# Kernel optimization log

Measured on AMD Instinct MI355X. Metric: run time of the kernel, lower is better.

Reference implementation:

```python
"""One layer of a hybrid decoder trunk: parallel DSA-style sparse attention and RWKV-7 time-mixing branches with a Griffin-style gated merge, then a SwiGLU FFN, a Gemma-3n-style per-layer embedding, and a final RMSNorm.

Inputs:
  x         (BATCH, SEQ, D_MODEL) float32  residual stream
  p         (DEPTH, BATCH, SEQ, D_PLE) float32  per-layer input embeddings
  positions (BATCH, SEQ) int32  rotary positions
  plus all learned parameters, each stacked with a leading DEPTH axis.
Output: (BATCH, SEQ, D_MODEL).
"""
import jax, jax.numpy as jnp
from jax import lax

D_MODEL = 4096
BATCH = 2
SEQ = 8192
DEPTH = 1

N_HEADS_A = 16
HEAD_DIM_A = 128
N_KV_A = 4
D_A = N_HEADS_A * HEAD_DIM_A
KV_DIM = N_KV_A * HEAD_DIM_A
N_HEADS_IDX = 16
HEAD_DIM_IDX = 128
D_IDX_Q = N_HEADS_IDX * HEAD_DIM_IDX
TOPK_MAX = 256
Q_BLOCK = 128
ROPE_THETA = 10000.0
HEAD_DIM_B = 64
D_B = 2048
N_HEADS_B = D_B // HEAD_DIM_B
LORA_DECAY = 96
LORA_A = 96
LORA_GATE = 256
GN_EPS = 64e-5
IN_SIZES = (D_A, KV_DIM, KV_DIM, D_IDX_Q, HEAD_DIM_IDX, N_HEADS_IDX, D_B, D_B, D_B)
D_IN = D_A + 2 * KV_DIM + D_IDX_Q + HEAD_DIM_IDX + N_HEADS_IDX + 3 * D_B
D_FF = ((8 * D_MODEL // 3 + 255) // 256) * 256
D_PLE = 256
RMS_EPS = 1e-6


def _rms(x):
    x32 = x.astype(jnp.float32)
    return (x32 * lax.rsqrt(jnp.mean(x32 * x32, axis=-1, keepdims=True) + RMS_EPS)).astype(x.dtype)


def rmsnorm(x, g):
    return _rms(x) * g


def rope(t, positions):
    d = t.shape[-1]
    inv_freq = ROPE_THETA ** (-jnp.arange(0, d, 2, dtype=jnp.float32) / d)
    ang = positions.astype(jnp.float32)[..., None] * inv_freq
    cos = jnp.cos(ang)[:, :, None, :].astype(t.dtype)
    sin = jnp.sin(ang)[:, :, None, :].astype(t.dtype)
    t1, t2 = t[..., : d // 2], t[..., d // 2:]
    return jnp.concatenate([t1 * cos - t2 * sin, t1 * sin + t2 * cos], axis=-1)


def token_shift(t):
    return jnp.pad(t, ((0, 0), (1, 0), (0, 0)))[:, :-1]


def split_in(proj):
    outs, start = [], 0
    for size in IN_SIZES:
        outs.append(proj[..., start:start + size])
        start += size
    return outs


def dsa_attention(q, k, v, q_idx, k_idx, w_idx):
    """q: (B,S,H,hd); k,v: (B,S,G,hd); q_idx: (B,S,HI,dI); k_idx: (B,S,dI); w_idx: (B,S,HI).
    Indexer I[t,s] = sum_h w[t,h] relu(q_idx[t,h].k_idx[s]); each query keeps top-k causal keys,
    gathers them and runs softmax attention over the gathered set only. Returns (B,S,D_A)."""
    B, S = q.shape[0], q.shape[1]
    topk = min(TOPK_MAX, S // 4)
    nb = S // Q_BLOCK
    key_pos = jnp.arange(S)

    def to_blocks(t):
        return jnp.moveaxis(t.reshape((B, nb, Q_BLOCK) + t.shape[2:]), 1, 0)

    def one_block(args):
        blk, q_blk, qi_blk, wi_blk = args
        q_pos = blk * Q_BLOCK + jnp.arange(Q_BLOCK)
        causal = key_pos[None, :] <= q_pos[:, None]
        logits = jnp.einsum('bqhd,bsd->bqhs', qi_blk, k_idx) * (HEAD_DIM_IDX ** -0.5)
        score = jnp.einsum('bqh,bqhs->bqs', wi_blk, jax.nn.relu(logits)).astype(jnp.float32)
        score = jnp.where(causal[None], score, -jnp.inf)
        _, idx = lax.top_k(score, topk)
        k_sel = jax.vmap(lambda kk, ii: kk[ii])(k, idx)
        v_sel = jax.vmap(lambda vv, ii: vv[ii])(v, idx)
        qg = q_blk.reshape(B, Q_BLOCK, N_KV_A, N_HEADS_A // N_KV_A, HEAD_DIM_A)
        s = jnp.einsum('bqgnd,bqkgd->bqgnk', qg, k_sel).astype(jnp.float32) * (HEAD_DIM_A ** -0.5)
        valid = idx <= q_pos[None, :, None]
        s = jnp.where(valid[:, :, None, None, :], s, -jnp.inf)
        prob = jax.nn.softmax(s, axis=-1).astype(v.dtype)
        o = jnp.einsum('bqgnk,bqkgd->bqgnd', prob, v_sel)
        return o.reshape(B, Q_BLOCK, D_A)

    out = lax.map(one_block, (jnp.arange(nb), to_blocks(q), to_blocks(q_idx), to_blocks(w_idx)))
    return jnp.moveaxis(out, 0, 1).reshape(B, S, D_A)


def rwkv7_time_mix(xn, r, k, v, mu_rkv, mu_wag, w0, w1, w2, a0, a1, a2, g1, g2,
                   k_k, k_a, r_k, ln_w, ln_b):
    """RWKV-7 time mixing. xn: (B,S,D); r,k,v: (B,S,D_B) from the combined projection. Returns (B,S,D_B)."""
    B, S, _ = xn.shape
    dt = xn.dtype
    r = r + (token_shift(r) - r) * mu_rkv[0]
    k = k + (token_shift(k) - k) * mu_rkv[1]
    v = v + (token_shift(v) - v) * mu_rkv[2]
    xx = token_shift(xn) - xn
    xw = xn + xx * mu_wag[0]
    xa = xn + xx * mu_wag[1]
    xg = xn + xx * mu_wag[2]
    w = -jax.nn.softplus(-(w0 + jnp.tanh(xw @ w1) @ w2)) - 0.5
    decay = jnp.exp(-jnp.exp(w.astype(jnp.float32)))
    a = jax.nn.sigmoid(a0 + (xa @ a1) @ a2)
    g = jax.nn.sigmoid(xg @ g1) @ g2
    kk = (k * k_k).astype(jnp.float32).reshape(B, S, N_HEADS_B, HEAD_DIM_B)
    kk = kk / jnp.maximum(jnp.linalg.norm(kk, axis=-1, keepdims=True), 1e-12)
    k = k * (1.0 + (a - 1.0) * k_a)

    def heads(t):
        return jnp.moveaxis(t.astype(jnp.float32).reshape(B, S, N_HEADS_B, HEAD_DIM_B), 1, 0)

    a_h = a.astype(jnp.float32).reshape(B, S, N_HEADS_B, HEAD_DIM_B)
    xs = (heads(r), heads(decay), heads(k), heads(v),
          jnp.moveaxis(-kk, 1, 0), jnp.moveaxis(kk * a_h, 1, 0))

    def step(state, inp):
        r_t, w_t, k_t, v_t, a_t, b_t = inp
        sa = jnp.einsum('bhij,bhj->bhi', state, a_t)
        state = (state * w_t[:, :, None, :] + sa[..., None] * b_t[:, :, None, :]
                 + v_t[..., None] * k_t[:, :, None, :])
        return state, jnp.einsum('bhij,bhj->bhi', state, r_t)

    state0 = jnp.zeros((B, N_HEADS_B, HEAD_DIM_B, HEAD_DIM_B), jnp.float32)
    _, y = lax.scan(step, state0, xs)
    y = jnp.moveaxis(y, 0, 1)
    mu = jnp.mean(y, axis=-1, keepdims=True)
    var = jnp.mean(jnp.square(y - mu), axis=-1, keepdims=True)
    y = ((y - mu) * lax.rsqrt(var + GN_EPS)).reshape(B, S, D_B).astype(dt) * ln_w + ln_b
    rh = r.reshape(B, S, N_HEADS_B, HEAD_DIM_B)
    kh = k.reshape(B, S, N_HEADS_B, HEAD_DIM_B)
    vh = v.reshape(B, S, N_HEADS_B, HEAD_DIM_B)
    bonus = jnp.sum(rh * kh * r_k, axis=-1, keepdims=True) * vh
    return (y + bonus.reshape(B, S, D_B)) * g


def setup_inputs(seed: int = 0) -> dict:
    key = jax.random.key(seed)
    ks = jax.random.split(key, 40)
    L, D = DEPTH, D_MODEL

    def nrm(k, shape, scale):
        return jax.random.normal(k, shape, jnp.float32) * scale

    def uni(k, shape):
        return jax.random.uniform(k, shape, jnp.float32)

    return {
        "x": nrm(ks[0], (BATCH, SEQ, D), 1.0),
        "p": nrm(ks[1], (L, BATCH, SEQ, D_PLE), 1.0),
        "positions": jnp.broadcast_to(jnp.arange(SEQ, dtype=jnp.int32), (BATCH, SEQ)),
        "norm_mix": 1.0 + nrm(ks[2], (L, D), 0.02),
        "w_in": nrm(ks[3], (L, D, D_IN), D ** -0.5),
        "mu_rkv": uni(ks[4], (L, 3, D_B)),
        "mu_wag": uni(ks[5], (L, 3, D)),
        "w0": nrm(ks[6], (L, D_B), 0.5),
        "w1": nrm(ks[7], (L, D, LORA_DECAY), D ** -0.5),
        "w2": nrm(ks[8], (L, LORA_DECAY, D_B), 0.1 * LORA_DECAY ** -0.5),
        "a0": nrm(ks[9], (L, D_B), 0.1),
        "a1": nrm(ks[10], (L, D, LORA_A), D ** -0.5),
        "a2": nrm(ks[11], (L, LORA_A, D_B), 0.1 * LORA_A ** -0.5),
        "g1": nrm(ks[12], (L, D, LORA_GATE), D ** -0.5),
        "g2": nrm(ks[13], (L, LORA_GATE, D_B), LORA_GATE ** -0.5),
        "k_k": 0.85 + nrm(ks[14], (L, D_B), 0.02),
        "k_a": 1.0 + nrm(ks[15], (L, D_B), 0.02),
        "r_k": nrm(ks[16], (L, N_HEADS_B, HEAD_DIM_B), 0.05),
        "ln_w": 1.0 + nrm(ks[17], (L, D_B), 0.02),
        "ln_b": nrm(ks[18], (L, D_B), 0.02),
        "w_pa": nrm(ks[19], (L, D_A, D), D_A ** -0.5),
        "w_pb": nrm(ks[20], (L, D_B, D), D_B ** -0.5),
        "w_gate": nrm(ks[21], (L, D, 2 * D), D ** -0.5),
        "b_gate": nrm(ks[22], (L, 2 * D), 0.02),
        "w_o": nrm(ks[23], (L, D, D), D ** -0.5),
        "norm_ffn": 1.0 + nrm(ks[24], (L, D), 0.02),
        "w_ffn1": nrm(ks[25], (L, D, D_FF), D ** -0.5),
        "w_ffn3": nrm(ks[26], (L, D, D_FF), D ** -0.5),
        "w_ffn2": nrm(ks[27], (L, D_FF, D), D_FF ** -0.5),
        "w_ple_gate": nrm(ks[28], (L, D, D), D ** -0.5),
        "w_ple": nrm(ks[29], (L, D_PLE, D), D_PLE ** -0.5),
        "norm_final": 1.0 + nrm(ks[30], (D,), 0.02),
    }


def reference(x, p, positions, norm_mix, w_in, mu_rkv, mu_wag, w0, w1, w2, a0, a1, a2,
              g1, g2, k_k, k_a, r_k, ln_w, ln_b, w_pa, w_pb, w_gate, b_gate, w_o,
              norm_ffn, w_ffn1, w_ffn3, w_ffn2, w_ple_gate, w_ple, norm_final):
    B, S, _ = x.shape
    h = x
    for i in range(DEPTH):
        xn = rmsnorm(h, norm_mix[i])
        q, k, v, qi, ki, wi, rb, kb, vb = split_in(xn @ w_in[i])
        q = rope(q.reshape(B, S, N_HEADS_A, HEAD_DIM_A), positions)
        k = rope(k.reshape(B, S, N_KV_A, HEAD_DIM_A), positions)
        v = v.reshape(B, S, N_KV_A, HEAD_DIM_A)
        qi = rope(qi.reshape(B, S, N_HEADS_IDX, HEAD_DIM_IDX), positions)
        ki = rope(ki[:, :, None, :], positions)[:, :, 0, :]
        wi = wi * (N_HEADS_IDX ** -0.5)
        y_a = dsa_attention(q, k, v, qi, ki, wi) @ w_pa[i]
        y_b = rwkv7_time_mix(xn, rb, kb, vb, mu_rkv[i], mu_wag[i], w0[i], w1[i], w2[i],
                             a0[i], a1[i], a2[i], g1[i], g2[i], k_k[i], k_a[i], r_k[i],
                             ln_w[i], ln_b[i]) @ w_pb[i]
        gates = jax.nn.sigmoid(xn @ w_gate[i] + b_gate[i])
        g_a, g_b = gates[..., :D_MODEL], gates[..., D_MODEL:]
        h = h + (g_a * y_a + g_b * y_b) @ w_o[i]
        xf = rmsnorm(h, norm_ffn[i])
        h = h + (jax.nn.silu(xf @ w_ffn1[i]) * (xf @ w_ffn3[i])) @ w_ffn2[i]
        h = h + jax.nn.sigmoid(_rms(h) @ w_ple_gate[i]) * (p[i] @ w_ple[i])
    return rmsnorm(h, norm_final)
```

## Files before the change

kernel.hip:

```cpp
#include <hip/hip_runtime.h>
#include <cstdio>
#include <cstdint>
__device__ __forceinline__ int lane_opaque() { int l; asm volatile("v_mbcnt_lo_u32_b32 %0, -1, 0\n\tv_mbcnt_hi_u32_b32 %0, -1, %0" : "=v"(l)); return l; }

namespace pg8 {
#define PG8_LAS __attribute__((address_space(3)))
typedef unsigned short bf16_t;
typedef short bf16x8 __attribute__((ext_vector_type(8)));
typedef float f32x4 __attribute__((ext_vector_type(4)));
typedef unsigned u32x4 __attribute__((ext_vector_type(4)));
constexpr int BM = 256, BK = 64, HALF = 128, HTB = HALF * BK * 2  , STAGE_BYTES = 8 * HTB, NXCD = 8, WGM = 8;

__host__ __device__ __forceinline__ int lds_byte(int r, int c) { const int st = (r >> 4) * 2 + (c >> 5), rr = r & 15, cc = c & 31, ob = rr * 64 + cc * 2; return st * 1024 + (ob ^ (((ob >> 9) & 1) << 5)); }
__host__ __device__ __forceinline__ void stage_rc(int b, int& R, int& C) { const int st = b / 1024, sb = b % 1024, swz = sb ^ (((sb >> 9) & 1) << 5); R = (st >> 1) * 16 + swz / 64; C = (st & 1) * 32 + (swz % 64) / 2; }
__host__ __device__ __forceinline__ int perm32(int rho) { const int n = rho >> 4, i = rho & 15; return 8 * (i >> 2) + 4 * n + (i & 3); }

struct Unit { int pm, pn; };
struct Gemm { const bf16_t* A; const bf16_t* Bt; int M, N, K; };

struct StaticOrder {
    int nM, nN, nwg, G, c;
    __host__ __device__ void init(int M, int N, int G_, int c_) { nM = M / BM; nN = N / BM; nwg = nM * nN; G = G_; c = c_; }
    __host__ __device__ bool next(int i, Unit& u) const {
        const long L = (long)i * G + c; if (L >= nwg) return false;
        int wgid = (int)L; { const int q = nwg / NXCD, r = nwg % NXCD, xcd = wgid % NXCD, off = wgid / NXCD; wgid = (xcd < r ? xcd * (q + 1) : r * (q + 1) + (xcd - r) * q) + off; }
        const int nig = WGM * nN, gid = wgid / nig, fm = gid * WGM, gsz = (nM - fm) < WGM ? (nM - fm) : WGM;
        u.pm = fm + ((wgid % nig) % gsz); u.pn = (wgid % nig) / gsz; return true;
    }
    __device__ __forceinline__ void a_ready(const Unit&) const {}
    __device__ __forceinline__ void done(const Unit&) const {}
};
__device__ __forceinline__ unsigned cvt_pk_bf16(float lo, float hi) { unsigned r; asm volatile("v_cvt_pk_bf16_f32 %0, %1, %2" : "=v"(r) : "v"(lo), "v"(hi)); return r; }
template <class Epi, class Sched, bool ALIGN_EPI = false, bool SP2 = false>
__device__ __forceinline__ void gemm_phase(PG8_LAS unsigned char* lds, const Gemm g, const Sched& S, const Epi& E, const int wid) {
    const int lane = lane_opaque(), tid = wid * 64 + lane, wr = wid >> 2, wc = wid & 3, fr = lane & 15, fq = lane >> 4;
    const int K = g.K, nt = K / BK;
    unsigned voffA[2], voffB[2];
#pragma unroll
    for (int i = 0; i < 2; ++i) { int R, C; stage_rc(tid * 16 + i * 8192, R, C); const int Rb = Epi::PERM ? ((R & ~31) + perm32(R & 31)) : R;
        voffA[i] = (unsigned)(R * K + C) * 2u; voffB[i] = (unsigned)(Rb * K + C) * 2u; }
    const size_t kstep = (size_t)(BK * 2);
    const size_t hstep = (size_t)HALF * K * 2;
    const size_t tstep = 2 * hstep;
    const unsigned ldsw = (unsigned)wid * 1024u;
    const int aoff = lds_byte(wr * 64 + fr, fq * 8), boff = lds_byte(wc * 32 + fr, fq * 8);
#define PG8_SA(b, h) (((b) * 2 + (h)) * HTB)
#define PG8_SB(b, h) ((4 + (b) * 2 + (h)) * HTB)
#define PG8_STAGE(bufoff, gbase, voff) do { _Pragma("unroll") for (int _i = 0; _i < 2; ++_i) \
        __builtin_amdgcn_global_load_lds((const unsigned*)((const char*)(gbase) + (voff)[_i]), (PG8_LAS unsigned*)(lds + (bufoff) + ldsw + _i * 8192), 16, 0, 0); } while (0)
#define PG8_LDA(dst, b, h) do { _Pragma("unroll") for (int m = 0; m < 4; ++m) _Pragma("unroll") for (int k = 0; k < 2; ++k) dst[m][k] = *(const PG8_LAS bf16x8*)(lds + PG8_SA(b, h) + aoff + m * 2048 + k * 1024); } while (0)
#define PG8_LDB(dst, b, h) do { _Pragma("unroll") for (int n = 0; n < 2; ++n) _Pragma("unroll") for (int k = 0; k < 2; ++k) dst[n][k] = *(const PG8_LAS bf16x8*)(lds + PG8_SB(b, h) + boff + n * 2048 + k * 1024); } while (0)
#define PG8_MMA(ai, bj, At, Bt) do { __builtin_amdgcn_s_setprio(1); _Pragma("unroll") for (int m = 0; m < 4; ++m) _Pragma("unroll") for (int n = 0; n < 2; ++n) _Pragma("unroll") for (int k = 0; k < 2; ++k) \
        acc[ai][bj][m][n] = __builtin_amdgcn_mfma_f32_16x16x32_bf16(Bt[n][k], At[m][k], acc[ai][bj][m][n], 0, 0, 0); __builtin_amdgcn_s_setprio(0); } while (0)
#define PG8_WAIT_V(n) asm volatile("s_waitcnt vmcnt(" #n ")" ::: "memory")
#define PG8_WAIT_L(n) asm volatile("s_waitcnt lgkmcnt(" #n ")" ::: "memory")
#define PG8_BAR __builtin_amdgcn_s_barrier()
#define PG8_SCHED __builtin_amdgcn_sched_barrier(0)
    Unit cur, nxt; int ui = 0;
    if (!S.next(0, cur)) return;
    f32x4 acc[2][2][4][2];
#pragma unroll
    for (int a = 0; a < 2; ++a)
#pragma unroll
        for (int b = 0; b < 2; ++b)
#pragma unroll
            for (int m = 0; m < 4; ++m)
#pragma unroll
                for (int n = 0; n < 2; ++n) acc[a][b][m][n] = (f32x4){0.f, 0.f, 0.f, 0.f};
    bf16x8 At[4][2], B0[2][2], B1[2][2];
    const char* cA = (const char*)g.A + (size_t)cur.pm * tstep; const char* cB = (const char*)g.Bt + (size_t)cur.pn * tstep;
    S.a_ready(cur);
    if constexpr (SP2) {
        PG8_STAGE(PG8_SB(0, 0), cB, voffB); PG8_STAGE(PG8_SB(0, 1), cB + hstep, voffB); PG8_STAGE(PG8_SA(0, 0), cA, voffA); PG8_STAGE(PG8_SA(0, 1), cA + hstep, voffA);
        if (wr == 1) PG8_BAR;
        PG8_WAIT_V(2); PG8_BAR;
        PG8_STAGE(PG8_SB(1, 0), cB + kstep, voffB); PG8_STAGE(PG8_SA(1, 0), cA + kstep, voffA); PG8_STAGE(PG8_SB(1, 1), cB + hstep + kstep, voffB);
        PG8_WAIT_V(6); PG8_BAR;
    } else {
        PG8_STAGE(PG8_SB(0, 0), cB, voffB); PG8_STAGE(PG8_SA(0, 0), cA, voffA); PG8_STAGE(PG8_SB(0, 1), cB + hstep, voffB); PG8_STAGE(PG8_SA(0, 1), cA + hstep, voffA);
        if (wr == 1) PG8_BAR;
        PG8_WAIT_V(4); PG8_BAR;
        PG8_STAGE(PG8_SB(1, 0), cB + kstep, voffB); PG8_STAGE(PG8_SA(1, 0), cA + kstep, voffA); PG8_STAGE(PG8_SB(1, 1), cB + hstep + kstep, voffB);
        PG8_WAIT_V(6); PG8_BAR;
    }
    for (;;) {
        const bool has_next = S.next(ui + 1, nxt);
        const char* nA = has_next ? (const char*)g.A + (size_t)nxt.pm * tstep : cA; const char* nB = has_next ? (const char*)g.Bt + (size_t)nxt.pn * tstep : cB;
        for (int t = 0; t < nt; t += 2) {
            const bool last = (t == nt - 2);
            const char* a1 = cA + (size_t)(t + 1) * kstep;
            const char* a2 = last ? nA : cA + (size_t)(t + 2) * kstep; const char* b2 = last ? nB : cB + (size_t)(t + 2) * kstep;
            const char* a3 = a2 + kstep; const char* b3 = b2 + kstep;
            if (last && has_next) S.a_ready(nxt);
            if constexpr (SP2) {
            PG8_LDB(B0, 0, 0); PG8_LDB(B1, 0, 1); PG8_SCHED; PG8_LDA(At, 0, 0); PG8_STAGE(PG8_SA(1, 1), a1 + hstep, voffA);
            PG8_WAIT_V(8); PG8_WAIT_L(0); PG8_BAR; PG8_MMA(0, 0, At, B0); PG8_MMA(0, 1, At, B1); PG8_BAR; PG8_SCHED;
            PG8_LDA(At, 0, 1); PG8_STAGE(PG8_SB(0, 0), b2, voffB); PG8_STAGE(PG8_SB(0, 1), b2 + hstep, voffB); PG8_STAGE(PG8_SA(0, 0), a2, voffA);
            PG8_WAIT_V(8); PG8_WAIT_L(0); PG8_BAR; PG8_MMA(1, 0, At, B0); PG8_MMA(1, 1, At, B1); PG8_BAR; PG8_SCHED;
            PG8_LDB(B0, 1, 0); PG8_LDB(B1, 1, 1); PG8_SCHED; PG8_LDA(At, 1, 0); PG8_STAGE(PG8_SA(0, 1), a2 + hstep, voffA);
            PG8_WAIT_V(8); PG8_WAIT_L(0); PG8_BAR; PG8_MMA(0, 0, At, B0); PG8_MMA(0, 1, At, B1); PG8_BAR; PG8_SCHED;
            PG8_LDA(At, 1, 1); PG8_STAGE(PG8_SB(1, 0), b3, voffB); PG8_STAGE(PG8_SB(1, 1), b3 + hstep, voffB); PG8_STAGE(PG8_SA(1, 0), a3, voffA);
            PG8_WAIT_V(8); PG8_WAIT_L(0); PG8_BAR; PG8_MMA(1, 0, At, B0); PG8_MMA(1, 1, At, B1); PG8_BAR; PG8_SCHED;
            } else {
            PG8_LDB(B0, 0, 0); PG8_SCHED; PG8_LDA(At, 0, 0); PG8_STAGE(PG8_SA(1, 1), a1 + hstep, voffA);
            PG8_WAIT_L(8); PG8_BAR; PG8_WAIT_L(0); PG8_MMA(0, 0, At, B0); PG8_BAR; PG8_SCHED;
            PG8_LDB(B1, 0, 1); PG8_STAGE(PG8_SB(0, 0), b2, voffB);
            PG8_BAR; PG8_WAIT_L(0); PG8_MMA(0, 1, At, B1); PG8_BAR;
            PG8_LDA(At, 0, 1); PG8_STAGE(PG8_SA(0, 0), a2, voffA);
            PG8_BAR; PG8_WAIT_L(0); PG8_MMA(1, 0, At, B0); PG8_BAR; PG8_SCHED;
            PG8_STAGE(PG8_SB(0, 1), b2 + hstep, voffB);
            PG8_WAIT_V(6); PG8_BAR; PG8_MMA(1, 1, At, B1); PG8_BAR;
            PG8_LDB(B0, 1, 0); PG8_SCHED; PG8_LDA(At, 1, 0); PG8_STAGE(PG8_SA(0, 1), a2 + hstep, voffA);
            PG8_WAIT_L(8); PG8_BAR; PG8_WAIT_L(0); PG8_MMA(0, 0, At, B0); PG8_BAR; PG8_SCHED;
            PG8_LDB(B1, 1, 1); PG8_STAGE(PG8_SB(1, 0), b3, voffB);
            PG8_BAR; PG8_WAIT_L(0); PG8_MMA(0, 1, At, B1); PG8_BAR;
            PG8_LDA(At, 1, 1); PG8_STAGE(PG8_SA(1, 0), a3, voffA);
            PG8_BAR; PG8_WAIT_L(0); PG8_MMA(1, 0, At, B0); PG8_BAR; PG8_SCHED;
            PG8_STAGE(PG8_SB(1, 1), b3 + hstep, voffB);
            PG8_WAIT_V(6); PG8_BAR; PG8_MMA(1, 1, At, B1); PG8_BAR;
            }
        }
        if constexpr (ALIGN_EPI) { if (wr == 0) PG8_BAR; }
        if constexpr (!Epi::AFTER_DRAIN) { E(acc, cur, wr, wc, fr, fq); S.done(cur); }
        if (!has_next) break;
        if (!Epi::CHAIN || !E.keep(cur)) {
#pragma unroll
        for (int a = 0; a < 2; ++a)
#pragma unroll
            for (int b = 0; b < 2; ++b)
#pragma unroll
                for (int m = 0; m < 4; ++m)
#pragma unroll
                    for (int n = 0; n < 2; ++n) acc[a][b][m][n] = (f32x4){0.f, 0.f, 0.f, 0.f};
        }
        cur = nxt; cA = nA; cB = nB; ++ui;
        if constexpr (ALIGN_EPI) { if (wr == 1) PG8_BAR; }
    }
    PG8_WAIT_V(0);
    if constexpr (!ALIGN_EPI) { if (wr == 0) PG8_BAR; }
    PG8_BAR;
    if constexpr (Epi::AFTER_DRAIN) { E.fused(acc, cur, wr, wc, fr, fq, lds, wid, lane); S.done(cur); }
#undef PG8_SA
#undef PG8_SB
#undef PG8_STAGE
#undef PG8_LDA
#undef PG8_LDB
#undef PG8_MMA
#undef PG8_WAIT_V
#undef PG8_WAIT_L
#undef PG8_BAR
#undef PG8_SCHED
}
}

#define LAS __attribute__((address_space(3)))
#define XB_TMO      128
#define XB_XCNT(j)  (256  + 64 * (j))
#define XB_XSUB(j)  (1280 + 64 * (j))
#define XB_XGEN(j)  (2304 + 64 * (j))
#define XB_TOP      3328
#define XB_TOPGEN   3392
#define XCD_BAR_WORDS 3456
#define XB_SPIN_CAP (1u << 18)

__device__ __forceinline__ unsigned xb_ld(unsigned* p)              { return __hip_atomic_load(p, __ATOMIC_RELAXED, __HIP_MEMORY_SCOPE_AGENT); }
__device__ __forceinline__ unsigned xb_add(unsigned* p, unsigned v) { return __hip_atomic_fetch_add(p, v, __ATOMIC_RELAXED, __HIP_MEMORY_SCOPE_AGENT); }
__device__ __forceinline__ unsigned xb_xcc_id() { return (unsigned)__builtin_amdgcn_s_getreg((3 << 11) | 20) & 0xFu; }
#define XB_SPIN(cond, bar) do { unsigned _sp = 0; while (cond) { __builtin_amdgcn_s_sleep(1); \
    if ((++_sp & 255u) == 0u) { if (xb_ld(&(bar)[XB_TMO])) break; if (_sp > XB_SPIN_CAP) { atomicAdd(&(bar)[XB_TMO], 1u); break; } } } } while (0)

struct XcdBarrier {
    unsigned* bar; unsigned x;
    volatile LAS unsigned* st;
};

__device__ __forceinline__ XcdBarrier xcd_barrier_post(unsigned* bar, volatile LAS unsigned* st, const bool leader  ) {
    XcdBarrier b; b.bar = bar; b.x = xb_xcc_id(); b.st = st;
    if (leader) (void)xb_add(&bar[XB_XCNT(b.x)], 1u);
    return b;
}
__device__ __forceinline__ void xcd_barrier_complete(unsigned* bar, unsigned x, unsigned& nloc, unsigned& nx) {
    const unsigned G = gridDim.x * gridDim.y * gridDim.z;
    unsigned sum, cnt, mine, sp = 0u;
    for (;;) {
        sum = 0u; cnt = 0u; mine = 0u;
#pragma unroll
        for (unsigned j = 0; j < 16; ++j) { const unsigned c = xb_ld(&bar[XB_XCNT(j)]); sum += c; cnt += (c > 0u) ? 1u : 0u; mine = (j == x) ? c : mine; }
        if (sum == G) break;
        __builtin_amdgcn_s_sleep(1);
        if ((++sp & 255u) == 0u) { if (xb_ld(&bar[XB_TMO])) break; if (sp > XB_SPIN_CAP) { atomicAdd(&bar[XB_TMO], 1u); break; } }
    }
    nloc = mine > 0u ? mine : 1u; nx = cnt > 0u ? cnt : 1u;
}

__device__ __forceinline__ void xcd_barrier(const XcdBarrier& b, const bool leader  ) {
    asm volatile("s_waitcnt vmcnt(0)" ::: "memory");
    __syncthreads();
    if (leader) {
        unsigned* bar = b.bar;
        __builtin_amdgcn_s_waitcnt(0);
        unsigned nloc = b.st[0], nx = b.st[1];
        if (nloc == 0u) { xcd_barrier_complete(bar, b.x, nloc, nx); b.st[0] = nloc; b.st[1] = nx; }
        const unsigned old = xb_add(&bar[XB_XSUB(b.x)], 1u);
        const unsigned gen = old / nloc;
        if (old + 1u == (gen + 1u) * nloc) {
            __builtin_amdgcn_fence(__ATOMIC_RELEASE, "agent");
            asm volatile("s_waitcnt vmcnt(0)" ::: "memory");
            const unsigned og = xb_add(&bar[XB_TOP], 1u);
            const unsigned tg = og / nx;
            if (og + 1u == (tg + 1u) * nx) xb_add(&bar[XB_TOPGEN], 1u);
            else XB_SPIN(xb_ld(&bar[XB_TOPGEN]) == tg, bar);
            __builtin_amdgcn_fence(__ATOMIC_ACQUIRE, "agent");
            xb_add(&bar[XB_XGEN(b.x)], 1u);
            asm volatile("s_waitcnt vmcnt(0)" ::: "memory");
        } else {
            XB_SPIN(xb_ld(&bar[XB_XGEN(b.x)]) == gen, bar);
            __builtin_amdgcn_fence(__ATOMIC_ACQUIRE, "agent");
            asm volatile("s_waitcnt vmcnt(0)" ::: "memory");
        }
    }
    __syncthreads();
}

constexpr int BATCH = 2, SEQ = 8192, M = BATCH * SEQ, D = 4096;
constexpr int DA = 2048, KVD = 512, DIQ = 2048, HDI = 128, NHI = 16, DB = 2048, NHB = 32, HDB = 64;
constexpr int DIN = 11408, DFF = 11008, DPLE = 256, TOPK = 256;
constexpr int NCAT = 81 * 256;
constexpr int N13 = 2 * DFF;
constexpr int LORA_LD = 1024;
constexpr float RMS_EPS = 1e-6f, GN_EPS = 64e-5f;

#define GAS __attribute__((address_space(1)))
typedef unsigned short bf16;
typedef unsigned v4u __attribute__((ext_vector_type(4)));
typedef unsigned v2u __attribute__((ext_vector_type(2)));
typedef float f32x4 __attribute__((ext_vector_type(4)));
typedef float f32x16 __attribute__((ext_vector_type(16)));
typedef float f32x2 __attribute__((ext_vector_type(2)));
typedef short bf16x8 __attribute__((ext_vector_type(8)));
typedef GAS unsigned gu32;
#define RLX_AGENT __ATOMIC_RELAXED, __HIP_MEMORY_SCOPE_AGENT
#define LDS_WAIT() asm volatile("s_waitcnt lgkmcnt(0)" ::: "memory")
#define VM_WAIT() asm volatile("s_waitcnt vmcnt(0)" ::: "memory")
#define DI __device__ __forceinline__

DI unsigned f2bf(float f) { unsigned u = __builtin_bit_cast(unsigned, f); return (u + 0x7fffu + ((u >> 16) & 1u)) >> 16; }
DI unsigned pk2(float lo, float hi) { return f2bf(lo) | (f2bf(hi) << 16); }
DI float bf_lo(unsigned w) { return __builtin_bit_cast(float, w << 16); }
DI float bf_hi(unsigned w) { return __builtin_bit_cast(float, w & 0xffff0000u); }
DI float bf2f(bf16 h) { return __builtin_bit_cast(float, ((unsigned)h) << 16); }
DI float sigmoidf_(float z) { return 1.0f / (1.0f + __expf(-z)); }
DI float wave_sum(float v) {
#pragma unroll
    for (int o = 1; o < 64; o <<= 1) v += __shfl_xor(v, o);
    return v;
}

namespace epi {
using pg8::Unit; using pg8::BM; using pg8::HALF; using pg8::cvt_pk_bf16;
typedef pg8::f32x4 f4;
DI v4u pack8(const f4& a, const f4& b) { v4u w; w.x = cvt_pk_bf16(a[0], a[1]); w.y = cvt_pk_bf16(a[2], a[3]); w.z = cvt_pk_bf16(b[0], b[1]); w.w = cvt_pk_bf16(b[2], b[3]); return w; }
DI void unpack8(const v4u& w, f4& a, f4& b) { a[0] = bf_lo(w.x); a[1] = bf_hi(w.x); a[2] = bf_lo(w.y); a[3] = bf_hi(w.y); b[0] = bf_lo(w.z); b[1] = bf_hi(w.z); b[2] = bf_lo(w.w); b[3] = bf_hi(w.w); }

struct InProj {
    static constexpr bool PERM = true, AFTER_DRAIN = false, CHAIN = false;
    bf16 *q, *k, *v, *qi, *ki, *rb, *kb, *vb, *lora, *gates; float* wi;
    const float *rstd, *rcos, *rsin;
    DI bool keep(const Unit&) const { return false; }
    DI void operator()(f4 (&acc)[2][2][4][2], const Unit& u, int wr, int wc, int fr, int fq) const {
        { const int ln_ = lane_opaque(); fr = ln_ & 15; fq = ln_ >> 4; }
        const int pn = u.pn, row0 = u.pm * BM + wr * 64 + fr;
        int kind = 0, ld, cb; bf16* dst;
        float rsv[2][4];
#pragma unroll
        for (int ai = 0; ai < 2; ++ai)
#pragma unroll
            for (int m = 0; m < 4; ++m) rsv[ai][m] = rstd[row0 + ai * HALF + m * 16];
        if (pn < 8)       { kind = 1; dst = q;  ld = DA;  cb = pn * 256; }
        else if (pn < 10) { kind = 1; dst = k;  ld = KVD; cb = (pn - 8) * 256; }
        else if (pn < 12) { dst = v;  ld = KVD; cb = (pn - 10) * 256; }
        else if (pn < 20) { kind = 1; dst = qi; ld = DIQ; cb = (pn - 12) * 256; }
        else if (pn == 20){ kind = 2; dst = ki; ld = HDI; cb = 0; }
        else if (pn < 29) { dst = rb; ld = DB; cb = (pn - 21) * 256; }
        else if (pn < 37) { dst = kb; ld = DB; cb = (pn - 29) * 256; }
        else if (pn < 45) { dst = vb; ld = DB; cb = (pn - 37) * 256; }
        else if (pn < 49) { dst = lora; ld = LORA_LD; cb = (pn - 45) * 256; }
        else              { dst = gates; ld = 2 * D; cb = (pn - 49) * 256; }
        if (kind == 0) {
#pragma unroll
            for (int ai = 0; ai < 2; ++ai)
#pragma unroll
                for (int m = 0; m < 4; ++m) { const int row = row0 + ai * HALF + m * 16; const float rs = rsv[ai][m];
#pragma unroll
                    for (int bj = 0; bj < 2; ++bj) *(v4u*)(dst + (size_t)row * ld + cb + bj * HALF + wc * 32 + 8 * fq) = pack8(acc[ai][bj][m][0] * rs, acc[ai][bj][m][1] * rs); }
        } else if (kind == 1 || wc < 2) {
            const int hb = cb + (wc >> 1) * 128, dd0 = (wc & 1) * 32 + 8 * fq;
#pragma unroll
            for (int ai = 0; ai < 2; ++ai)
#pragma unroll
              for (int mp = 0; mp < 2; ++mp) {
                f4 cv[2][2], sv[2][2];
#pragma unroll
                for (int mm = 0; mm < 2; ++mm) { const size_t to = (size_t)(row0 + ai * HALF + (2 * mp + mm) * 16) * 64 + dd0; cv[mm][0] = *(const f4*)(rcos + to); cv[mm][1] = *(const f4*)(rcos + to + 4); sv[mm][0] = *(const f4*)(rsin + to); sv[mm][1] = *(const f4*)(rsin + to + 4); }
                asm volatile("" ::: "memory");
#pragma unroll
                for (int mm = 0; mm < 2; ++mm) { const int m = 2 * mp + mm, row = row0 + ai * HALF + m * 16; const float rs = rsv[ai][m];
                    const f4 c0 = cv[mm][0], c1 = cv[mm][1], s0 = sv[mm][0], s1 = sv[mm][1];
                    const f4 a0 = acc[ai][0][m][0] * rs, a1 = acc[ai][0][m][1] * rs, b0 = acc[ai][1][m][0] * rs, b1 = acc[ai][1][m][1] * rs;
                    bf16* p = dst + (size_t)row * ld + hb + dd0;
                    *(v4u*)(p)      = pack8(a0 * c0 - b0 * s0, a1 * c1 - b1 * s1);
                    *(v4u*)(p + 64) = pack8(a0 * s0 + b0 * c0, a1 * s1 + b1 * c1); }
                asm volatile("" ::: "memory"); }
        } else if (wc == 2 && fq < 2) {
#pragma unroll
            for (int ai = 0; ai < 2; ++ai)
#pragma unroll
                for (int m = 0; m < 4; ++m) { const int row = row0 + ai * HALF + m * 16; const float rs = rsv[ai][m] * 0.25f;
                    *(f4*)(wi + (size_t)row * 16 + 8 * fq) = acc[ai][0][m][0] * rs; *(f4*)(wi + (size_t)row * 16 + 8 * fq + 4) = acc[ai][0][m][1] * rs; }
        }
    }
};

struct LoraUp {
    static constexpr bool PERM = true, AFTER_DRAIN = false, CHAIN = false;
    float* decay; bf16 *aout, *gout; const float *w0, *a0;
    DI bool keep(const Unit&) const { return false; }
    DI void operator()(f4 (&acc)[2][2][4][2], const Unit& u, int wr, int wc, int fr, int fq) const {
        { const int ln_ = lane_opaque(); fr = ln_ & 15; fq = ln_ >> 4; }
        const int which = u.pm >> 6, row0 = (u.pm & 63) * BM + wr * 64 + fr, col0 = (u.pn & 7) * BM + wc * 32 + 8 * fq;
        if (which == 0) {
#pragma unroll
            for (int bj = 0; bj < 2; ++bj) { const int col = col0 + bj * HALF; const f4 z0 = *(const f4*)(w0 + col), z1 = *(const f4*)(w0 + col + 4);
#pragma unroll
                for (int ai = 0; ai < 2; ++ai)
#pragma unroll
                    for (int m = 0; m < 4; ++m) { const size_t off = (size_t)(row0 + ai * HALF + m * 16) * DB + col;
                        f4 x0 = acc[ai][bj][m][0] + z0, x1 = acc[ai][bj][m][1] + z1;
#pragma unroll
                        for (int e = 0; e < 4; ++e) { x0[e] = __expf(-0.6065306597126334f * sigmoidf_(x0[e])); x1[e] = __expf(-0.6065306597126334f * sigmoidf_(x1[e])); }
                        *(f4*)(decay + off) = x0; *(f4*)(decay + off + 4) = x1;
                        asm volatile("" ::: "memory"); } }
        } else if (which == 1) {
#pragma unroll
            for (int bj = 0; bj < 2; ++bj) { const int col = col0 + bj * HALF; const f4 z0 = *(const f4*)(a0 + col), z1 = *(const f4*)(a0 + col + 4);
#pragma unroll
                for (int ai = 0; ai < 2; ++ai)
#pragma unroll
                    for (int m = 0; m < 4; ++m) { const size_t off = (size_t)(row0 + ai * HALF + m * 16) * DB + col;
                        f4 x0 = acc[ai][bj][m][0] + z0, x1 = acc[ai][bj][m][1] + z1;
#pragma unroll
                        for (int e = 0; e < 4; ++e) { x0[e] = sigmoidf_(x0[e]); x1[e] = sigmoidf_(x1[e]); }
                        *(v4u*)(aout + off) = pack8(x0, x1);
                        asm volatile("" ::: "memory"); } }
        } else {
#pragma unroll
            for (int bj = 0; bj < 2; ++bj)
#pragma unroll
                for (int ai = 0; ai < 2; ++ai)
#pragma unroll
                    for (int m = 0; m < 4; ++m) *(v4u*)(gout + (size_t)(row0 + ai * HALF + m * 16) * DB + col0 + bj * HALF) = pack8(acc[ai][bj][m][0], acc[ai][bj][m][1]);
        }
    }
};

struct GateMix {
    static constexpr bool PERM = true, AFTER_DRAIN = false, CHAIN = true;
    const bf16* gates; const float* bgate; bf16* mout;
    DI bool keep(const Unit& u) const { return u.pm < 64; }
    DI void operator()(f4 (&acc)[2][2][4][2], const Unit& u, int wr, int wc, int fr, int fq) const {
        { const int ln_ = lane_opaque(); fr = ln_ & 15; fq = ln_ >> 4; }
        const int which = u.pm >> 6, row0 = (u.pm & 63) * BM + wr * 64 + fr, col0 = (u.pn & 15) * BM + wc * 32 + 8 * fq;
        f4 ba[2][2], bb[2][2];
#pragma unroll
        for (int bj = 0; bj < 2; ++bj) { const int col = col0 + bj * HALF; ba[bj][0] = *(const f4*)(bgate + col); ba[bj][1] = *(const f4*)(bgate + col + 4); bb[bj][0] = *(const f4*)(bgate + D + col); bb[bj][1] = *(const f4*)(bgate + D + col + 4); }
#pragma unroll
        for (int ai = 0; ai < 2; ++ai)
#pragma unroll
          for (int mp = 0; mp < 2; ++mp) {
            v4u zbv[2][2], zav[2][2];
#pragma unroll
            for (int mm = 0; mm < 2; ++mm)
#pragma unroll
                for (int bj = 0; bj < 2; ++bj) { const size_t go = (size_t)(row0 + ai * HALF + (2 * mp + mm) * 16) * (2 * D) + col0 + bj * HALF;
                    zbv[mm][bj] = *(const v4u*)(gates + go + D); if (which == 0) zav[mm][bj] = *(const v4u*)(gates + go); else zav[mm][bj] = (v4u){0u, 0u, 0u, 0u}; }
            asm volatile("" ::: "memory");
#pragma unroll
            for (int mm = 0; mm < 2; ++mm) { const int m = 2 * mp + mm, row = row0 + ai * HALF + m * 16;
#pragma unroll
                for (int bj = 0; bj < 2; ++bj) { const int col = col0 + bj * HALF;
                    f4 zb0, zb1; unpack8(zbv[mm][bj], zb0, zb1); zb0 += bb[bj][0]; zb1 += bb[bj][1];
                    if (which == 0) {
                        f4 za0, za1; unpack8(zav[mm][bj], za0, za1); za0 += ba[bj][0]; za1 += ba[bj][1];
#pragma unroll
                        for (int t = 0; t < 4; ++t) {
                            acc[ai][bj][m][0][t] *= (1.0f + __expf(-zb0[t])) / (1.0f + __expf(-za0[t]));
                            acc[ai][bj][m][1][t] *= (1.0f + __expf(-zb1[t])) / (1.0f + __expf(-za1[t])); }
                    } else {
                        f4 o0, o1;
#pragma unroll
                        for (int t = 0; t < 4; ++t) { o0[t] = acc[ai][bj][m][0][t] * sigmoidf_(zb0[t]); o1[t] = acc[ai][bj][m][1][t] * sigmoidf_(zb1[t]); }
                        *(v4u*)(mout + (size_t)row * D + col) = pack8(o0, o1);
                    } } }
            asm volatile("" ::: "memory");
          }
    }
};

struct Resid {
    static constexpr bool PERM = true, AFTER_DRAIN = false, CHAIN = false;
    const float* base; float* out; bf16* outb; float* ss;
    DI bool keep(const Unit&) const { return false; }
    DI void operator()(f4 (&acc)[2][2][4][2], const Unit& u, int wr, int wc, int fr, int fq) const {
        { const int ln_ = lane_opaque(); fr = ln_ & 15; fq = ln_ >> 4; }
        const int row0 = u.pm * BM + wr * 64 + fr, col0 = u.pn * BM + wc * 32 + 8 * fq;
#pragma unroll
        for (int ai = 0; ai < 2; ++ai) {
            f4 b0[4][2], b1[4][2];
#pragma unroll
            for (int m = 0; m < 4; ++m)
#pragma unroll
                for (int bj = 0; bj < 2; ++bj) { const size_t off = (size_t)(row0 + ai * HALF + m * 16) * D + col0 + bj * HALF; b0[m][bj] = *(const f4*)(base + off); b1[m][bj] = *(const f4*)(base + off + 4); }
            asm volatile("" ::: "memory");
#pragma unroll
            for (int m = 0; m < 4; ++m) { const int row = row0 + ai * HALF + m * 16; float s = 0.f;
#pragma unroll
                for (int bj = 0; bj < 2; ++bj) { const size_t off = (size_t)row * D + col0 + bj * HALF;
                    const f4 h0 = b0[m][bj] + acc[ai][bj][m][0], h1 = b1[m][bj] + acc[ai][bj][m][1];
                    *(f4*)(out + off) = h0; *(f4*)(out + off + 4) = h1; *(v4u*)(outb + off) = pack8(h0, h1);
                    s += (h0[0] * h0[0] + h0[1] * h0[1]) + (h0[2] * h0[2] + h0[3] * h0[3]) + (h1[0] * h1[0] + h1[1] * h1[1]) + (h1[2] * h1[2] + h1[3] * h1[3]); }
                s += __shfl_xor(s, 16); s += __shfl_xor(s, 32);
                if (fq == 0) atomicAdd(ss + row, s); }
            asm volatile("" ::: "memory");
        }
    }
};

struct FfnUp {
    static constexpr bool PERM = true, AFTER_DRAIN = false, CHAIN = false;
    const float* ss; bf16* uout;
    DI bool keep(const Unit&) const { return false; }
    DI void operator()(f4 (&acc)[2][2][4][2], const Unit& u, int wr, int wc, int fr, int fq) const {
        { const int ln_ = lane_opaque(); fr = ln_ & 15; fq = ln_ >> 4; }
        const int row0 = u.pm * BM + wr * 64 + fr, col0 = u.pn * HALF + wc * 32 + 8 * fq;
        float rr[2][4];
#pragma unroll
        for (int ai = 0; ai < 2; ++ai)
#pragma unroll
            for (int m = 0; m < 4; ++m) rr[ai][m] = ss[row0 + ai * HALF + m * 16];
#pragma unroll
        for (int ai = 0; ai < 2; ++ai)
#pragma unroll
            for (int m = 0; m < 4; ++m) { const int row = row0 + ai * HALF + m * 16; const float r = __builtin_amdgcn_rsqf(rr[ai][m] * (1.0f / D) + RMS_EPS);
                f4 o0, o1;
#pragma unroll
                for (int e = 0; e < 4; ++e) { const float a0 = acc[ai][0][m][0][e] * r, a1 = acc[ai][0][m][1][e] * r;
                    o0[e] = a0 * sigmoidf_(a0) * (acc[ai][1][m][0][e] * r); o1[e] = a1 * sigmoidf_(a1) * (acc[ai][1][m][1][e] * r); }
                *(v4u*)(uout + (size_t)row * DFF + col0) = pack8(o0, o1); }
    }
};

struct StoreBf {
    static constexpr bool PERM = true, AFTER_DRAIN = false, CHAIN = false;
    bf16* o; int ld;
    DI bool keep(const Unit&) const { return false; }
    DI void operator()(f4 (&acc)[2][2][4][2], const Unit& u, int wr, int wc, int fr, int fq) const {
        { const int ln_ = lane_opaque(); fr = ln_ & 15; fq = ln_ >> 4; }
        const int row0 = u.pm * BM + wr * 64 + fr, col0 = u.pn * BM + wc * 32 + 8 * fq;
#pragma unroll
        for (int ai = 0; ai < 2; ++ai)
#pragma unroll
            for (int m = 0; m < 4; ++m)
#pragma unroll
                for (int bj = 0; bj < 2; ++bj) *(v4u*)(o + (size_t)(row0 + ai * HALF + m * 16) * ld + col0 + bj * HALF) = pack8(acc[ai][bj][m][0], acc[ai][bj][m][1]);
    }
};

struct PleGate {
    static constexpr bool PERM = true, AFTER_DRAIN = false, CHAIN = false;
    float* h; const bf16* pp; const float* ss_in; float* ss_out;
    DI bool keep(const Unit&) const { return false; }
    DI void operator()(f4 (&acc)[2][2][4][2], const Unit& u, int wr, int wc, int fr, int fq) const {
        { const int ln_ = lane_opaque(); fr = ln_ & 15; fq = ln_ >> 4; }
        const int row0 = u.pm * BM + wr * 64 + fr, col0 = u.pn * BM + wc * 32 + 8 * fq;
        float rr[2][4];
#pragma unroll
        for (int ai = 0; ai < 2; ++ai)
#pragma unroll
            for (int m = 0; m < 4; ++m) rr[ai][m] = ss_in[row0 + ai * HALF + m * 16];
#pragma unroll
        for (int ai = 0; ai < 2; ++ai)
#pragma unroll
            for (int mp = 0; mp < 2; ++mp) {
                v4u pv[2][2]; f4 h0v[2][2], h1v[2][2];
#pragma unroll
                for (int mm = 0; mm < 2; ++mm)
#pragma unroll
                    for (int bj = 0; bj < 2; ++bj) { const size_t off = (size_t)(row0 + ai * HALF + (2 * mp + mm) * 16) * D + col0 + bj * HALF;
                        pv[mm][bj] = *(const v4u*)(pp + off); h0v[mm][bj] = *(const f4*)(h + off); h1v[mm][bj] = *(const f4*)(h + off + 4); }
                asm volatile("" ::: "memory");
#pragma unroll
                for (int mm = 0; mm < 2; ++mm) { const int m = 2 * mp + mm, row = row0 + ai * HALF + m * 16; const float r = __builtin_amdgcn_rsqf(rr[ai][m] * (1.0f / D) + RMS_EPS); float s = 0.f;
#pragma unroll
                    for (int bj = 0; bj < 2; ++bj) { const size_t off = (size_t)row * D + col0 + bj * HALF;
                        f4 p0, p1; unpack8(pv[mm][bj], p0, p1);
                        f4 h0 = h0v[mm][bj], h1 = h1v[mm][bj];
#pragma unroll
                        for (int t = 0; t < 4; ++t) { h0[t] += sigmoidf_(acc[ai][bj][m][0][t] * r) * p0[t]; h1[t] += sigmoidf_(acc[ai][bj][m][1][t] * r) * p1[t]; }
                        *(f4*)(h + off) = h0; *(f4*)(h + off + 4) = h1;
                        s += (h0[0] * h0[0] + h0[1] * h0[1]) + (h0[2] * h0[2] + h0[3] * h0[3]) + (h1[0] * h1[0] + h1[1] * h1[1]) + (h1[2] * h1[2] + h1[3] * h1[3]); }
                    s += __shfl_xor(s, 16); s += __shfl_xor(s, 32);
                    if (fq == 0) atomicAdd(ss_out + row, s); }
                asm volatile("" ::: "memory");
            }
    }
};

struct Stack3Order {
    int G, c;
    DI bool next(int i, Unit& u) const { const int L = i * G + c; if (L >= 1536) return false; const int which = L >> 9, r = L & 511; u.pm = which * 64 + (r & 63); u.pn = which * 8 + (r >> 6); return true; }
    DI void a_ready(const Unit&) const {}
    DI void done(const Unit&) const {}
};
struct ChainOrder {
    pg8::StaticOrder so;
    DI bool next(int i, Unit& u) const { Unit t; if (!so.next(i >> 1, t)) return false; const int which = i & 1; u.pm = which * 64 + t.pm; u.pn = which * 16 + t.pn; return true; }
    DI void a_ready(const Unit&) const {}
    DI void done(const Unit&) const {}
};
}

constexpr size_t MiB = 1u << 20;
constexpr size_t WS_CTL = 0, CTL_ZERO_BYTES = 1 * MiB;
constexpr int CW_TMO = 0, CW_BAR = 4096;
constexpr size_t SS1_OFF = 256 * 1024, SS2_OFF = 320 * 1024, SS3_OFF = 384 * 1024;
constexpr size_t WS_RSTDX = 1 * MiB;
constexpr size_t WS_BONUS = 2 * MiB;
constexpr size_t WS_RCOS = 4 * MiB, WS_RSIN = 8 * MiB;
constexpr size_t WS_WI = 12 * MiB;
constexpr size_t WS_PB = 13 * MiB;
constexpr size_t WS_WPAB = 24 * MiB;
constexpr size_t WS_WO = 56 * MiB, WS_WPG = 88 * MiB;
constexpr size_t WS_WPLE = 120 * MiB;
constexpr size_t WS_WL2 = 122 * MiB;
constexpr size_t WS_R1 = 126 * MiB;
constexpr size_t WS_WCAT = 126 * MiB;
constexpr size_t WS_XB = 288 * MiB;
constexpr size_t WS_SCORE = 126 * MiB;
constexpr size_t WS_IDX = 1252 * MiB;
constexpr size_t WS_DECAY = 126 * MiB;
constexpr size_t WS_AOUT = 254 * MiB;
constexpr size_t WS_ALORA = 318 * MiB;
constexpr size_t WS_W13 = 126 * MiB;
constexpr size_t WS_W2 = 318 * MiB;
constexpr size_t WS_Q = 416 * MiB, WS_K = 480 * MiB, WS_V = 496 * MiB, WS_QI = 512 * MiB, WS_KI = 576 * MiB;
constexpr size_t WS_RB = 580 * MiB, WS_KB = 644 * MiB, WS_VB = 708 * MiB, WS_LORA = 772 * MiB, WS_GATES = 804 * MiB;
constexpr size_t WS_Y = 416 * MiB;
constexpr size_t WS_MIX = 416 * MiB;
constexpr size_t WS_H1B = 544 * MiB;
constexpr size_t WS_U = 672 * MiB;
constexpr size_t WS_H2B = 416 * MiB;
constexpr size_t WS_PP = 544 * MiB;
constexpr size_t WS_AO = 1060 * MiB;
constexpr size_t WS_GOUT = 1188 * MiB;
constexpr size_t WS_END = 1268 * MiB;

constexpr int RING_OFF = 0, RING_BYTES = 131072;
constexpr int LDSCTL_OFF = RING_BYTES, MISC_OFF = LDSCTL_OFF + 320;
constexpr int LDS_BYTES = 147456;
constexpr int NWAVES = 8;

struct Args {
    const float* in[32]; float* out; unsigned char* ws; int ph_lo, ph_hi;
};
enum { I_X = 0, I_P, I_POS, I_NORM_MIX, I_W_IN, I_MU_RKV, I_MU_WAG, I_W0, I_W1, I_W2, I_A0, I_A1, I_A2, I_G1, I_G2, I_KK, I_KA, I_RK, I_LNW, I_LNB,
       I_WPA, I_WPB, I_WGATE, I_BGATE, I_WO, I_NORM_FFN, I_WFFN1, I_WFFN3, I_WFFN2, I_WPLEG, I_WPLE, I_NORM_FINAL };

struct TrSrc { const float* p; int ld, col0, nvalid, kvalid; const float* ksc; const float* mu; int mumode; };
DI void tr_item(const TrSrc& s, bf16* WT, int dK, int n0, int k0, LAS unsigned* T, int lane) {
    const int ng = lane & 15, kq = lane >> 4;
    f32x4 v[8][2]; f32x2 sc[8];
    const bool nok = 4 * ng < s.nvalid;
#pragma unroll
    for (int st = 0; st < 8; ++st) { const int k = k0 + 8 * st + 2 * kq;
#pragma unroll
        for (int j = 0; j < 2; ++j) v[st][j] = (nok && k + j < s.kvalid) ? *(const f32x4*)(s.p + (size_t)(k + j) * s.ld + s.col0 + 4 * ng) : (f32x4){0.f, 0.f, 0.f, 0.f};
        f32x2 c = {1.f, 1.f};
        if (s.ksc) c = *(const f32x2*)(s.ksc + k);
        if (s.mumode == 1) { const f32x2 m = *(const f32x2*)(s.mu + k); c = c * (1.0f - m); } else if (s.mumode == 2) { const f32x2 m = *(const f32x2*)(s.mu + k); c = c * m; }
        sc[st] = c; }
#pragma unroll
    for (int st = 0; st < 8; ++st) { const int kp = 4 * st + kq;
#pragma unroll
        for (int i = 0; i < 4; ++i) T[(4 * ng + i) * 32 + (kp ^ (4 * (ng & 7)))] = pk2(v[st][0][i] * sc[st][0], v[st][1][i] * sc[st][1]); }
    LDS_WAIT(); asm volatile("" ::: "memory");
#pragma unroll
    for (int j = 0; j < 8; ++j) { const int n = (lane >> 3) + 8 * j, c = lane & 7;
        *(GAS v4u*)(WT + (size_t)(n0 + n) * dK + k0 + 8 * c) = *(const LAS v4u*)(T + n * 32 + 4 * (c ^ ((n >> 2) & 7))); }
    LDS_WAIT(); asm volatile("" ::: "memory");
}
DI TrSrc src_wcat(const float* const* in, int n0) {
    TrSrc s; s.p = in[I_W_IN]; s.ld = DIN; s.col0 = 0; s.nvalid = 64; s.kvalid = D; s.ksc = in[I_NORM_MIX]; s.mu = nullptr; s.mumode = 0;
    const int tile = n0 >> 8, p = n0 & 255, bj = p >> 7, hh = (p >> 6) & 1;
    if (tile < 8)        s.col0 = 0    + (2 * tile + hh) * 128 + 64 * bj;
    else if (tile < 10)  s.col0 = 2048 + (2 * (tile - 8) + hh) * 128 + 64 * bj;
    else if (tile < 12)  s.col0 = 2560 + (tile - 10) * 256 + p;
    else if (tile < 20)  s.col0 = 3072 + (2 * (tile - 12) + hh) * 128 + 64 * bj;
    else if (tile == 20) { if (hh == 0) s.col0 = 5120 + 64 * bj; else if (bj == 0) { s.col0 = 5248; s.nvalid = 16; } else s.nvalid = 0; }
    else if (tile < 45)  s.col0 = 5264 + (tile - 21) * 256 + p;
    else if (tile < 49)  { const int c = (tile - 45) * 256 + p;
        const int seg = c < 128 ? 0 : c < 256 ? 1 : c < 512 ? 2 : c < 640 ? 3 : c < 768 ? 4 : 5, sbeg = seg == 0 ? 0 : seg == 1 ? 128 : seg == 2 ? 256 : seg == 3 ? 512 : seg == 4 ? 640 : 768;
        const int kind = seg % 3;
        s.p = in[kind == 0 ? I_W1 : (kind == 1 ? I_A1 : I_G1)]; s.ld = kind == 2 ? 256 : 96; s.col0 = c - sbeg; s.mu = in[I_MU_WAG] + kind * D; s.mumode = seg < 3 ? 1 : 2;
        if (kind != 2) s.nvalid = (s.col0 == 0) ? 64 : 32; }
    else { s.p = in[I_WGATE]; s.ld = 2 * D; s.col0 = (tile - 49) * 256 + p; }
    return s;
}
DI TrSrc src_plain(const float* p, int ld, int col0, int kvalid, const float* ksc) { TrSrc s; s.p = p; s.ld = ld; s.col0 = col0; s.nvalid = 64; s.kvalid = kvalid; s.ksc = ksc; s.mu = nullptr; s.mumode = 0; return s; }

DI void convert_set_a(const float* const* in, unsigned char* ws, LAS unsigned* scr, int gw, int NGW, int lane) {
    constexpr int I0 = (NCAT / 64) * (D / 64);
    constexpr int I6 = (DB / 64) * (256 / 64);
    constexpr int NITEMS = I0 + 3 * I6;
    for (int it = gw; it < NITEMS; it += NGW) {
        int r = it;
        if (r < I0) { const int nblk = NCAT / 64, kb = r / nblk, nb = r % nblk; tr_item(src_wcat(in, 64 * nb), (bf16*)(ws + WS_WCAT), D, 64 * nb, 64 * kb, scr, lane); continue; } r -= I0;
        { const int w = r / I6; r -= w * I6; const int nblk = DB / 64, kb = r / nblk, nb = r % nblk;
          tr_item(src_plain(in[w == 0 ? I_W2 : (w == 1 ? I_A2 : I_G2)], DB, 64 * nb, w == 2 ? 256 : 96, nullptr), (bf16*)(ws + WS_WL2) + (size_t)w * DB * 256, 256, 64 * nb, 64 * kb, scr, lane); }
    }
}
constexpr int A1_I1 = (D / 64) * (DA / 64), A1_I3 = (D / 64) * (D / 64), A1_I5 = (D / 64) * (DPLE / 64), A1_NITEMS = 2 * A1_I1 + 2 * A1_I3 + A1_I5;
DI void convert_a1_item(const float* const* in, unsigned char* ws, LAS unsigned* scr, int it, int lane) {
    int r = it;
    if (r < 2 * A1_I1) { const int w = r / A1_I1; r -= w * A1_I1; const int nblk = D / 64, kb = r / nblk, nb = r % nblk;
        tr_item(src_plain(in[w ? I_WPB : I_WPA], D, 64 * nb, DA, nullptr), (bf16*)(ws + WS_WPAB) + (size_t)w * D * DA, DA, 64 * nb, 64 * kb, scr, lane); return; } r -= 2 * A1_I1;
    if (r < 2 * A1_I3) { const int w = r / A1_I3; r -= w * A1_I3; const int nblk = D / 64, kb = r / nblk, nb = r % nblk;
        tr_item(src_plain(in[w ? I_WPLEG : I_WO], D, 64 * nb, D, nullptr), (bf16*)(ws + (w ? WS_WPG : WS_WO)), D, 64 * nb, 64 * kb, scr, lane); return; } r -= 2 * A1_I3;
    { const int nblk = D / 64, kb = r / nblk, nb = r % nblk; tr_item(src_plain(in[I_WPLE], D, 64 * nb, DPLE, nullptr), (bf16*)(ws + WS_WPLE), DPLE, 64 * nb, 64 * kb, scr, lane); }
}
DI void convert_set_b(const float* const* in, unsigned char* ws, LAS unsigned* scr, int gw, int NGW, int lane) {
    constexpr int I0 = (N13 / 64) * (D / 64);
    for (int it = gw; it < I0; it += NGW) {
        const int nblk = N13 / 64, kb = it / nblk, nb = it % nblk, n0 = 64 * nb, tile = n0 >> 8, p = n0 & 255;
        tr_item(src_plain(in[(p >> 7) ? I_WFFN3 : I_WFFN1], DFF, tile * 128 + (p & 127), D, in[I_NORM_FFN]), (bf16*)(ws + WS_W13), D, n0, 64 * kb, scr, lane);
    }
}
constexpr int W2_NITEMS = (D / 64) * (DFF / 64);
DI void convert_w2_item(const float* const* in, unsigned char* ws, LAS unsigned* scr, int it, int lane) {
    const int nblk = D / 64, kb = it / nblk, nb = it % nblk; tr_item(src_plain(in[I_WFFN2], D, 64 * nb, DFF, nullptr), (bf16*)(ws + WS_W2), DFF, 64 * nb, 64 * kb, scr, lane);
}
DI void prologue_rows(const float* const* in, unsigned char* ws, int gw, int NGW, int lane) {
    const float* x = in[I_X]; bf16* xb = (bf16*)(ws + WS_XB); float* rstd = (float*)(ws + WS_RSTDX);
    for (int m = gw; m < M; m += NGW) {
        const GAS f32x4* xr = (const GAS f32x4*)(x + (size_t)m * D) + lane; GAS v2u* o = (GAS v2u*)(xb + (size_t)m * D) + lane; float s = 0.f;
f32x4 xv[16];
#pragma unroll
        for (int j = 0; j < 16; ++j) xv[j] = xr[64 * j];
#pragma unroll
        for (int j = 0; j < 16; ++j) { const f32x4 v = xv[j]; s += (v.x * v.x + v.y * v.y) + (v.z * v.z + v.w * v.w); v2u w; w.x = pk2(v.x, v.y); w.y = pk2(v.z, v.w); o[64 * j] = w; }
        s = wave_sum(s);
        if (lane == 0) rstd[m] = 1.0f / sqrtf(s * (1.0f / D) + RMS_EPS);
    }
    const int* pos = (const int*)in[I_POS]; float* rc = (float*)(ws + WS_RCOS); float* rsn = (float*)(ws + WS_RSIN);
    for (int e = gw * 64 + lane; e < M * 64; e += NGW * 64) {
        const int m = e >> 6, i = e & 63; double inv = 1.0; for (int j = 0; j < i; ++j) inv *= 0.8659643233600653523;
        const double ang = (double)pos[m] * inv;
        const double qd = __builtin_rint(ang * 0.63661977236758134308); const int qi = (int)((long long)qd & 3);
        double r = __builtin_fma(-qd, 1.5707963267948965580, ang); r = __builtin_fma(-qd, 6.1232339957367658860e-17, r);
        const double r2 = r * r;
        const double sn = r * (1.0 + r2 * (-1.0 / 6 + r2 * (1.0 / 120 + r2 * (-1.0 / 5040 + r2 * (1.0 / 362880 + r2 * (-1.0 / 39916800 + r2 * (1.0 / 6227020800.0)))))));
        const double cs = 1.0 + r2 * (-0.5 + r2 * (1.0 / 24 + r2 * (-1.0 / 720 + r2 * (1.0 / 40320 + r2 * (-1.0 / 3628800 + r2 * (1.0 / 479001600.0 + r2 * (-1.0 / 87178291200.0)))))));
        const double c4 = (qi == 0) ? cs : (qi == 1) ? -sn : (qi == 2) ? -cs : sn;
        const double s4 = (qi == 0) ? sn : (qi == 1) ? cs : (qi == 2) ? -sn : -cs;
        rc[e] = (float)c4; rsn[e] = (float)s4;
    }
    const float* p = in[I_P]; bf16* pb = (bf16*)(ws + WS_PB);
    for (int e = gw * 64 + lane; e < M * DPLE / 4; e += NGW * 64) { const f32x4 v = ((const GAS f32x4*)p)[e]; v2u w; w.x = pk2(v.x, v.y); w.y = pk2(v.z, v.w); ((GAS v2u*)pb)[e] = w; }
}
DI void build_alora(unsigned char* ws, int gtid, int NT) {
    const bf16* L = (const bf16*)(ws + WS_LORA); bf16* A = (bf16*)(ws + WS_ALORA);
    for (int e = gtid; e < 3 * M * 32; e += NT) {
        const int which = e / (M * 32), r = e - which * (M * 32), m = r >> 5, j0 = (r & 31) * 8;
        f32x4 o0 = {0.f, 0.f, 0.f, 0.f}, o1 = o0;
        const int width = which == 2 ? 256 : 96, ca = which == 0 ? 0 : (which == 1 ? 128 : 256), cbb = which == 0 ? 512 : (which == 1 ? 640 : 768);
        if (j0 < width) {
            f32x4 c0, c1, p0 = {0.f, 0.f, 0.f, 0.f}, p1 = p0;
            epi::unpack8(*(const v4u*)(L + (size_t)m * LORA_LD + ca + j0), c0, c1);
            if ((m & (SEQ - 1)) != 0) epi::unpack8(*(const v4u*)(L + (size_t)(m - 1) * LORA_LD + cbb + j0), p0, p1);
            o0 = c0 + p0; o1 = c1 + p1;
            if (which == 0) {
#pragma unroll
                for (int t = 0; t < 4; ++t) { o0[t] = 1.0f - 2.0f / (__expf(2.0f * o0[t]) + 1.0f); o1[t] = 1.0f - 2.0f / (__expf(2.0f * o1[t]) + 1.0f); } }
            if (which == 2) {
#pragma unroll
                for (int t = 0; t < 4; ++t) { o0[t] = sigmoidf_(o0[t]); o1[t] = sigmoidf_(o1[t]); } }
        }
        *(v4u*)(A + ((size_t)which * M + m) * 256 + j0) = epi::pack8(o0, o1);
    }
}

constexpr int IDX_TS = 272;
constexpr int IDX_TILE_BYTES = 64 * IDX_TS;
constexpr int IDX_HIST_OFF = 2 * IDX_TILE_BYTES;

DI unsigned fkey(float f) { unsigned u = __builtin_bit_cast(unsigned, f); if (u == 0x80000000u) u = 0u; return (u & 0x80000000u) ? ~u : (u | 0x80000000u); }

DI void indexer_unit(unsigned char* ws, LAS unsigned char* lds, int b, int blk, float* scratch, int wave) {
    const int lane = lane_opaque(), tid = wave * 64 + lane;
    const bf16* qi = (const bf16*)(ws + WS_QI); const bf16* ki = (const bf16*)(ws + WS_KI); const float* wi = (const float*)(ws + WS_WI);
    const int t0 = blk * 32, mrow0 = b * SEQ + t0;
    const int r = lane & 31, kh = lane >> 5, aq = (r >> 2) & 1, ah = (r & 3) + 4 * (r >> 3);
    bf16x8 af[2][8]; f32x4 wg[2][4];
#pragma unroll
    for (int rt = 0; rt < 2; ++rt) {
        const bf16* src = qi + (size_t)(mrow0 + 4 * wave + 2 * rt + aq) * DIQ + ah * HDI + 8 * kh;
#pragma unroll
        for (int ks = 0; ks < 8; ++ks) af[rt][ks] = *(const bf16x8*)(src + 16 * ks);
        const float* wsrc = wi + (size_t)(mrow0 + 4 * wave + 2 * rt + kh) * NHI;
#pragma unroll
        for (int j = 0; j < 4; ++j) wg[rt][j] = *(const f32x4*)(wsrc + 4 * j) * 0.08838834764831845f;
    }
    const int nk = (t0 + 32 + 63) >> 6;
    const int lkey = tid >> 3, lpart = tid & 7;
    const bf16* kbase = ki + (size_t)(b * SEQ) * HDI;
    v4u st0, st1;
    { const v4u* g = (const v4u*)(kbase + (size_t)lkey * HDI + lpart * 16); st0 = g[0]; st1 = g[1]; }
    __syncthreads();
    { LAS v4u* d = (LAS v4u*)(lds + lkey * IDX_TS + lpart * 32); d[0] = st0; d[1] = st1; }
    __syncthreads();
#pragma unroll
    for (int rt = 0; rt < 2; ++rt) {
#pragma unroll
        for (int ks = 0; ks < 8; ++ks) asm volatile("; pin %0" : "+v"(af[rt][ks]));
#pragma unroll
        for (int j = 0; j < 4; ++j) asm volatile("; pin %0" : "+v"(wg[rt][j])); }
    for (int kt = 0; kt < nk; ++kt) {
        if (kt + 1 < nk) { const v4u* g = (const v4u*)(kbase + (size_t)((kt + 1) * 64 + lkey) * HDI + lpart * 16); st0 = g[0]; st1 = g[1]; }
        const LAS unsigned char* tb = lds + (kt & 1) * IDX_TILE_BYTES;
#pragma unroll
        for (int ct = 0; ct < 2; ++ct) {
            bf16x8 bfr[8];
#pragma unroll
            for (int ks = 0; ks < 8; ++ks) bfr[ks] = *(const LAS bf16x8*)(tb + (32 * ct + r) * IDX_TS + (16 * ks + 8 * kh) * 2);
#pragma unroll
            for (int rt = 0; rt < 2; ++rt) {
                f32x16 c;
#pragma unroll
                for (int j = 0; j < 16; ++j) c[j] = 0.f;
#pragma unroll
                for (int ks = 0; ks < 8; ++ks) c = __builtin_amdgcn_mfma_f32_32x32x16_bf16(af[rt][ks], bfr[ks], c, 0, 0, 0);
                float s = 0.f;
#pragma unroll
                for (int j = 0; j < 16; ++j) s += wg[rt][j >> 2][j & 3] * __builtin_amdgcn_fmed3f(c[j], 0.f, 3.0e38f);
                scratch[(size_t)(4 * wave + 2 * rt + kh) * SEQ + kt * 64 + 32 * ct + r] = s;
            }
        }
        if (kt + 1 < nk) { LAS v4u* d = (LAS v4u*)(lds + ((kt + 1) & 1) * IDX_TILE_BYTES + lkey * IDX_TS + lpart * 32); d[0] = st0; d[1] = st1; }
        asm volatile("s_waitcnt lgkmcnt(0)" ::: "memory"); __builtin_amdgcn_s_barrier(); asm volatile("" ::: "memory");
    }
}

DI void select_unit(unsigned char* ws, LAS unsigned char* lds, int b, int blk, const float* scratch, int wave) {
    int* idx = (int*)(ws + WS_IDX);
    LAS unsigned* hist = (LAS unsigned*)(lds + IDX_HIST_OFF + wave * 8192);
    for (int qq = 0; qq < 4; ++qq) {
        const int lane = lane_opaque(); const unsigned long long lt_mask = (1ull << lane) - 1ull;
        const int ql = wave * 4 + qq, t = blk * 32 + ql, n = t + 1;
        const float* sc = scratch + (size_t)ql * SEQ; int* out = idx + (size_t)(b * SEQ + t) * TOPK;
        if (n <= TOPK) { for (int e = lane; e < TOPK; e += 64) out[e] = (e < n) ? e : 0; continue; }
        const int n4 = (n + 3) >> 2;
        v4u key[32];
#pragma unroll
        for (int j = 0; j < 32; ++j) { key[j] = (v4u){0u, 0u, 0u, 0u};
            if (64 * j < n4) { const int gi = 64 * j + lane; if (gi < n4) { const f32x4 v = *(const f32x4*)(sc + 4 * gi); const int e0 = 4 * gi;
                key[j].x = fkey(v[0]); key[j].y = (e0 + 1 < n) ? fkey(v[1]) : 0u; key[j].z = (e0 + 2 < n) ? fkey(v[2]) : 0u; key[j].w = (e0 + 3 < n) ? fkey(v[3]) : 0u; } } }
        unsigned prefix = 0u, pmask = 0u; int kk = TOPK;
        for (int pass = 0; pass < 4; ++pass) {
            const int shift = 24 - 8 * pass;
#pragma unroll
            for (int z = 0; z < 8; ++z) *(LAS v4u*)(hist + 4 * (lane + 64 * z)) = (v4u){0u, 0u, 0u, 0u};
            LAS unsigned* hc = hist + 256 * (lane & 7);
#pragma unroll
            for (int j = 0; j < 32; ++j) if (64 * j < n4) {
#pragma unroll
                for (int c = 0; c < 4; ++c) { const unsigned u = key[j][c]; if ((u & pmask) == prefix) __hip_atomic_fetch_add(hc + ((u >> shift) & 255u), 1u, __ATOMIC_RELAXED, __HIP_MEMORY_SCOPE_WORKGROUP); } }
            LDS_WAIT(); asm volatile("" ::: "memory");
            v4u hs = {0u, 0u, 0u, 0u};
#pragma unroll
            for (int z = 0; z < 8; ++z) hs += *(const LAS v4u*)(hist + 256 * z + 4 * lane);
            const int c0 = (int)hs.x, c1 = (int)hs.y, c2 = (int)hs.z, c3 = (int)hs.w;
            const int T = c0 + c1 + c2 + c3; int S = T;
#pragma unroll
            for (int o = 1; o < 64; o <<= 1) { const int v = __shfl_down(S, o); if (lane + o < 64) S += v; }
            const int E = S - T;
            const bool found = (E < kk) && (kk <= S);
            int d = 0, knew = 0;
            if (found) { int run = E;
                if (run + c3 >= kk) { d = 4 * lane + 3; knew = kk - run; } else { run += c3;
                if (run + c2 >= kk) { d = 4 * lane + 2; knew = kk - run; } else { run += c2;
                if (run + c1 >= kk) { d = 4 * lane + 1; knew = kk - run; } else { run += c1; d = 4 * lane; knew = kk - run; } } } }
            const unsigned long long fm = __ballot(found); const int src = fm ? (int)__builtin_ctzll(fm) : 0;
            d = __shfl(d, src); knew = __shfl(knew, src);
            prefix |= ((unsigned)d) << shift; pmask |= 0xffu << shift; kk = knew;
            asm volatile("" ::: "memory");
        }
        int pos = 0, eqt = 0;
#pragma unroll
        for (int j = 0; j < 32; ++j) if (64 * j < n4) {
            bool eq[4], gt[4]; unsigned long long em[4]; int eq_before = eqt;
#pragma unroll
            for (int c = 0; c < 4; ++c) { const unsigned u = key[j][c]; eq[c] = (u == prefix); gt[c] = (u > prefix); em[c] = __ballot(eq[c]); eq_before += __builtin_popcountll(em[c] & lt_mask); }
            bool take[4]; unsigned long long tm[4]; int tk_before = pos, run_eq = eq_before;
#pragma unroll
            for (int c = 0; c < 4; ++c) { take[c] = gt[c] || (eq[c] && run_eq < kk); run_eq += eq[c] ? 1 : 0; tm[c] = __ballot(take[c]); tk_before += __builtin_popcountll(tm[c] & lt_mask); }
            int slot = tk_before;
#pragma unroll
            for (int c = 0; c < 4; ++c) { if (take[c]) { if (slot < TOPK) out[slot] = 256 * j + 4 * lane + c; ++slot; } }
#pragma unroll
            for (int c = 0; c < 4; ++c) { pos += __builtin_popcountll(tm[c]); eqt += __builtin_popcountll(em[c]); }
        }
    }
}

DI void indexer_phase(unsigned char* ws, LAS unsigned char* lds, int wave) {
    float* scratch = (float*)(ws + WS_SCORE) + (size_t)blockIdx.x * 32 * SEQ;
    for (int pr = blockIdx.x; pr < 256; pr += gridDim.x) {
        const int b = pr >> 7, j = pr & 127;
        for (int half = 0; half < 2; ++half) { const int blk = half ? 255 - j : j;
            indexer_unit(ws, lds, b, blk, scratch, wave);
            VM_WAIT(); __syncthreads();
#ifndef REP_SEL
#define REP_SEL 1
#endif
            for (int rs_ = 0; rs_ < REP_SEL; ++rs_) select_unit(ws, lds, b, blk, scratch, wave);
            VM_WAIT(); __syncthreads(); }
    }
}

typedef int v4i __attribute__((ext_vector_type(4)));
#define ATT_FENCE() asm volatile("" ::: "memory")
DI void attn_worker(unsigned char* ws, LAS unsigned char* lds, LAS unsigned* qctr, int wave) {
    const int lane = lane_opaque();
    const bf16* q = (const bf16*)(ws + WS_Q); const bf16* kbuf = (const bf16*)(ws + WS_K); const bf16* vbuf = (const bf16*)(ws + WS_V);
    const int* idx = (const int*)(ws + WS_IDX); bf16* ao = (bf16*)(ws + WS_AO);
    LAS int* idl = (LAS int*)(lds); LAS float* pl = (LAS float*)(lds + 1024);
    const int G = gridDim.x, bg = blockIdx.x & 7, b = bg >> 2, g = bg & 3;
    const int nbk = (G - bg + 7) >> 3, rank = blockIdx.x >> 3, nq = (SEQ - rank + nbk - 1) / nbk;
    const int kr = lane & 15, kq = lane >> 4;
    const int kg = lane >> 4, dg = lane & 15;
    const bf16* kbase = kbuf + (size_t)(b * SEQ) * KVD + g * 128 + 8 * kq;
    const bf16* vbase = vbuf + (size_t)(b * SEQ) * KVD + g * 128 + 8 * dg;
    int qn; { unsigned v_ = 0u; if (lane == 0) v_ = __hip_atomic_fetch_add(qctr, 1u, __ATOMIC_RELAXED, __HIP_MEMORY_SCOPE_WORKGROUP); qn = __builtin_amdgcn_readfirstlane((int)v_); }
    int ixg[4]; bf16x8 qf[4];
    if (qn < nq) { const int mq = b * SEQ + rank + nbk * qn;
#pragma unroll
        for (int c = 0; c < 4; ++c) ixg[c] = idx[(size_t)mq * TOPK + lane + 64 * c];
#pragma unroll
        for (int ks = 0; ks < 4; ++ks) { if (kr < 4) qf[ks] = *(const bf16x8*)(q + (size_t)mq * DA + (4 * g + kr) * 128 + 32 * ks + 8 * kq); else qf[ks] = (bf16x8){0, 0, 0, 0, 0, 0, 0, 0}; } }
    while (qn < nq) {
        const int t = rank + nbk * qn, mq = b * SEQ + t, nvalid = (t + 1 < TOPK) ? t + 1 : TOPK;
#pragma unroll
        for (int c = 0; c < 4; ++c) idl[lane + 64 * c] = ixg[c];
        LDS_WAIT(); ATT_FENCE();
        int qn2; { unsigned v_ = 0u; if (lane == 0) v_ = __hip_atomic_fetch_add(qctr, 1u, __ATOMIC_RELAXED, __HIP_MEMORY_SCOPE_WORKGROUP); qn2 = __builtin_amdgcn_readfirstlane((int)v_); }
        if (qn2 < nq) { const int mq2 = b * SEQ + rank + nbk * qn2;
#pragma unroll
            for (int c = 0; c < 4; ++c) ixg[c] = idx[(size_t)mq2 * TOPK + lane + 64 * c]; }
        ATT_FENCE();
        int kidx[16];
#pragma unroll
        for (int kt = 0; kt < 16; ++kt) kidx[kt] = idl[64 * (kr >> 2) + 4 * kt + (kr & 3)];
        f32x4 s[16]; bf16x8 kf[3][2][4];
#pragma unroll
        for (int hg = 0; hg < 2; ++hg) {
#pragma unroll
            for (int j = 0; j < 2; ++j) { const bf16* kp = kbase + (size_t)kidx[2 * hg + j] * KVD;
#pragma unroll
                for (int ks = 0; ks < 4; ++ks) kf[hg][j][ks] = *(const bf16x8*)(kp + 32 * ks); }
            ATT_FENCE(); }
#pragma unroll
        for (int hg = 0; hg < 8; ++hg) {
            if (hg + 2 < 8) {
#pragma unroll
                for (int j = 0; j < 2; ++j) { const bf16* kp = kbase + (size_t)kidx[2 * (hg + 2) + j] * KVD;
#pragma unroll
                    for (int ks = 0; ks < 4; ++ks) kf[(hg + 2) % 3][j][ks] = *(const bf16x8*)(kp + 32 * ks); }
                ATT_FENCE(); }
#pragma unroll
            for (int j = 0; j < 2; ++j) { f32x4 a = {0.f, 0.f, 0.f, 0.f};
#pragma unroll
                for (int ks = 0; ks < 4; ++ks) a = __builtin_amdgcn_mfma_f32_16x16x32_bf16(kf[hg % 3][j][ks], qf[ks], a, 0, 0, 0);
                s[2 * hg + j] = a; }
        }
        if (qn2 < nq && kr < 4) { const int mq2 = b * SEQ + rank + nbk * qn2;
#pragma unroll
            for (int ks = 0; ks < 4; ++ks) qf[ks] = *(const bf16x8*)(q + (size_t)mq2 * DA + (4 * g + kr) * 128 + 32 * ks + 8 * kq); }
        ATT_FENCE();
        v4i ix[3][2]; v4u vv[3][8];
#pragma unroll
        for (int ch = 0; ch < 2; ++ch) {
            ix[ch][0] = *(const LAS v4i*)(idl + 64 * kg + 8 * ch); ix[ch][1] = *(const LAS v4i*)(idl + 64 * kg + 8 * ch + 4);
#pragma unroll
            for (int j = 0; j < 8; ++j) vv[ch][j] = *(const v4u*)(vbase + (size_t)ix[ch][j >> 2][j & 3] * KVD);
            ATT_FENCE(); }
        float mx = -3.0e38f;
#pragma unroll
        for (int kt = 0; kt < 16; ++kt)
#pragma unroll
            for (int e = 0; e < 4; ++e) { const bool ok = (64 * kq + 4 * kt + e) < nvalid; s[kt][e] = ok ? s[kt][e] * 0.08838834764831845f : -3.0e38f; mx = fmaxf(mx, s[kt][e]); }
        mx = fmaxf(mx, __shfl_xor(mx, 16)); mx = fmaxf(mx, __shfl_xor(mx, 32));
        float sum = 0.f;
#pragma unroll
        for (int kt = 0; kt < 16; ++kt)
#pragma unroll
            for (int e = 0; e < 4; ++e) { const bool ok = (64 * kq + 4 * kt + e) < nvalid; const float p = ok ? __expf(s[kt][e] - mx) : 0.f; s[kt][e] = p; sum += p; }
        sum += __shfl_xor(sum, 16); sum += __shfl_xor(sum, 32);
        const float inv = 1.0f / sum;
        if (kr < 4) {
#pragma unroll
            for (int kt = 0; kt < 16; ++kt) *(LAS f32x4*)(pl + kr * 256 + 64 * kq + 4 * kt) = s[kt] * inv; }
        LDS_WAIT(); ATT_FENCE();
        f32x2 acc[4][4];
#pragma unroll
        for (int h = 0; h < 4; ++h)
#pragma unroll
            for (int d = 0; d < 4; ++d) acc[h][d] = (f32x2){0.f, 0.f};
#pragma unroll
        for (int ch = 0; ch < 8; ++ch) {
            if (ch + 2 < 8) { const int c2 = (ch + 2) % 3;
                ix[c2][0] = *(const LAS v4i*)(idl + 64 * kg + 8 * (ch + 2)); ix[c2][1] = *(const LAS v4i*)(idl + 64 * kg + 8 * (ch + 2) + 4);
#pragma unroll
                for (int j = 0; j < 8; ++j) vv[c2][j] = *(const v4u*)(vbase + (size_t)ix[c2][j >> 2][j & 3] * KVD);
                ATT_FENCE(); }
            f32x4 pp[4][2];
#pragma unroll
            for (int h = 0; h < 4; ++h) { pp[h][0] = *(const LAS f32x4*)(pl + h * 256 + 64 * kg + 8 * ch); pp[h][1] = *(const LAS f32x4*)(pl + h * 256 + 64 * kg + 8 * ch + 4); }
#pragma unroll
            for (int j = 0; j < 8; ++j) { const v4u w = vv[ch % 3][j];
                const f32x2 v0 = {bf_lo(w.x), bf_hi(w.x)}, v1 = {bf_lo(w.y), bf_hi(w.y)}, v2 = {bf_lo(w.z), bf_hi(w.z)}, v3 = {bf_lo(w.w), bf_hi(w.w)};
#pragma unroll
                for (int h = 0; h < 4; ++h) { const float p = pp[h][j >> 2][j & 3]; const f32x2 p2 = {p, p};
                    acc[h][0] += p2 * v0; acc[h][1] += p2 * v1; acc[h][2] += p2 * v2; acc[h][3] += p2 * v3; }
            }
        }
#pragma unroll
        for (int h = 0; h < 4; ++h)
#pragma unroll
            for (int d = 0; d < 4; ++d) {
                acc[h][d][0] += __shfl_xor(acc[h][d][0], 16); acc[h][d][1] += __shfl_xor(acc[h][d][1], 16);
                acc[h][d][0] += __shfl_xor(acc[h][d][0], 32); acc[h][d][1] += __shfl_xor(acc[h][d][1], 32); }
        if (kg == 0) {
#pragma unroll
            for (int h = 0; h < 4; ++h) { v4u w; w.x = pk2(acc[h][0][0], acc[h][0][1]); w.y = pk2(acc[h][1][0], acc[h][1][1]); w.z = pk2(acc[h][2][0], acc[h][2][1]); w.w = pk2(acc[h][3][0], acc[h][3][1]);
                *(v4u*)(ao + (size_t)mq * DA + (4 * g + h) * 128 + 8 * dg) = w; } }
        LDS_WAIT(); ATT_FENCE();
        qn = qn2;
    }
}

constexpr int SC_STEPS = 32, SC_STEP_BYTES = 1344, SC_BUF_BYTES = SC_STEPS * SC_STEP_BYTES;
constexpr int SC_Y_OFF = 2 * SC_BUF_BYTES;

template <int CTRL> DI float dpp_add(float x) { return x + __builtin_bit_cast(float, __builtin_amdgcn_update_dpp(0, __builtin_bit_cast(int, x), CTRL, 0xf, 0xf, false)); }
DI float red16(float x) { x = dpp_add<0xB1>(x); x = dpp_add<0x4E>(x); x = dpp_add<0x141>(x); x = dpp_add<0x140>(x); return x; }

struct ScanRaw { v2u rc, rp, kc, kp, vc, vp, ac; f32x4 dc; };
struct ScanConst { f32x4 mu_r, mu_k, mu_v, kkw, kaw, rkw; };
DI f32x4 bf4(const v2u& w) { f32x4 r; r[0] = bf_lo(w.x); r[1] = bf_hi(w.x); r[2] = bf_lo(w.y); r[3] = bf_hi(w.y); return r; }

DI void scan_issue(ScanRaw& R, const unsigned char* ws, int b, int h, int t, int cg) {
    const bf16* rb = (const bf16*)(ws + WS_RB); const bf16* kb = (const bf16*)(ws + WS_KB); const bf16* vb = (const bf16*)(ws + WS_VB);
    const float* decay = (const float*)(ws + WS_DECAY); const bf16* av = (const bf16*)(ws + WS_AOUT);
    const size_t o = (size_t)(b * SEQ + t) * DB + h * HDB + 4 * cg;
    R.rc = *(const v2u*)(rb + o); R.kc = *(const v2u*)(kb + o); R.vc = *(const v2u*)(vb + o); R.dc = *(const f32x4*)(decay + o); R.ac = *(const v2u*)(av + o);
    if (t > 0) { R.rp = *(const v2u*)(rb + o - DB); R.kp = *(const v2u*)(kb + o - DB); R.vp = *(const v2u*)(vb + o - DB); }
    else { R.rp = (v2u){0u, 0u}; R.kp = (v2u){0u, 0u}; R.vp = (v2u){0u, 0u}; }
}
DI void scan_emit(const ScanRaw& R, const ScanConst& C, LAS float* sb, int cg, int qr, float* bonus_dst) {
    const f32x4 rc = bf4(R.rc), rp = bf4(R.rp), kc = bf4(R.kc), kp = bf4(R.kp), vc = bf4(R.vc), vp = bf4(R.vp), a = bf4(R.ac);
    const f32x4 r1 = rc + (rp - rc) * C.mu_r, k0 = kc + (kp - kc) * C.mu_k, v1 = vc + (vp - vc) * C.mu_v;
    const f32x4 kkv = k0 * C.kkw;
    const float nrm = sqrtf(red16((kkv[0] * kkv[0] + kkv[1] * kkv[1]) + (kkv[2] * kkv[2] + kkv[3] * kkv[3])));
    const f32x4 kkn = kkv * (1.0f / fmaxf(nrm, 1e-12f));
    const f32x4 k1 = k0 * (1.0f + (a - 1.0f) * C.kaw);
    const f32x4 rk = r1 * k1 * C.rkw;
    const float bc = red16((rk[0] + rk[1]) + (rk[2] + rk[3]));
    *(LAS f32x4*)(sb + 4 * cg) = R.dc; *(LAS f32x4*)(sb + 64 + 4 * cg) = -kkn; *(LAS f32x4*)(sb + 128 + 4 * cg) = kkn * a;
    *(LAS f32x4*)(sb + 192 + 4 * cg) = k1; *(LAS f32x4*)(sb + 256 + 4 * cg) = r1;
    if ((cg >> 2) == qr) *(LAS f32x4*)(sb + 320 + 4 * (cg & 3)) = v1;
    if (bonus_dst != nullptr && cg == 0) *bonus_dst = bc;
}
DI float red8(float x) { x = dpp_add<0xB1>(x); x = dpp_add<0x4E>(x); x = dpp_add<0x141>(x); return x; }
struct ScanVec { f32x4 w0, w1, a0, a1, b0, b1, k0, k1, r0, r1; float v; };
DI void scan_ld(ScanVec& V, const LAS float* sb, int cg, int vrow) {
    V.w0 = *(const LAS f32x4*)(sb + 8 * cg); V.w1 = *(const LAS f32x4*)(sb + 8 * cg + 4); V.a0 = *(const LAS f32x4*)(sb + 64 + 8 * cg); V.a1 = *(const LAS f32x4*)(sb + 64 + 8 * cg + 4);
    V.b0 = *(const LAS f32x4*)(sb + 128 + 8 * cg); V.b1 = *(const LAS f32x4*)(sb + 128 + 8 * cg + 4); V.k0 = *(const LAS f32x4*)(sb + 192 + 8 * cg); V.k1 = *(const LAS f32x4*)(sb + 192 + 8 * cg + 4);
    V.r0 = *(const LAS f32x4*)(sb + 256 + 8 * cg); V.r1 = *(const LAS f32x4*)(sb + 256 + 8 * cg + 4); V.v = sb[320 + vrow];
}
DI float scan_step(f32x4& s0, f32x4& s1, const ScanVec& V) {
    const f32x4 t0 = s0 * V.w0 + V.k0 * V.v, t1 = s1 * V.w1 + V.k1 * V.v;
    const f32x4 p = s0 * V.a0 + s1 * V.a1;
    const float sa = red8((p[0] + p[1]) + (p[2] + p[3]));
    s0 = t0 + V.b0 * sa; s1 = t1 + V.b1 * sa;
    const f32x4 q = s0 * V.r0 + s1 * V.r1;
    return red8((q[0] + q[1]) + (q[2] + q[3]));
}
DI void lds_signal(LAS unsigned* p, int lane) { asm volatile("s_waitcnt lgkmcnt(0)" ::: "memory"); if (lane == 0) __hip_atomic_fetch_add(p, 1u, __ATOMIC_RELAXED, __HIP_MEMORY_SCOPE_WORKGROUP); }
DI void lds_wait_ge(LAS unsigned* p, unsigned v) {
    unsigned spins = 0;
    while ((unsigned)__builtin_amdgcn_readfirstlane(__hip_atomic_load(p, __ATOMIC_RELAXED, __HIP_MEMORY_SCOPE_WORKGROUP)) < v) { __builtin_amdgcn_s_sleep(1); if (++spins > (1u << 24)) break; }
    asm volatile("" ::: "memory");
}
constexpr int SC_YW_OFF = 2 * SC_BUF_BYTES;
constexpr int SC_NSCAN = 2, SC_NLOAD = 2;

DI void scan_task(const float* const* in, unsigned char* ws, float* y, LAS unsigned char* lds, LAS unsigned* ctr, int task, int wave) {
    const int lane = lane_opaque();
    float* bonus = (float*)(ws + WS_BONUS);
    constexpr int NCHUNK = SEQ / SC_STEPS;
    const int bh = task >> 2, qr = task & 3, b = bh >> 5, h = bh & 31;
    if (wave < SC_NSCAN) {
        const int rl = lane >> 3, cg = lane & 7, vrow = 8 * wave + rl;
        f32x4 s0 = {0.f, 0.f, 0.f, 0.f}, s1 = s0;
        LAS float* yb = (LAS float*)(lds + SC_YW_OFF + wave * 1024);
        for (int c = 0; c < NCHUNK; ++c) {
            lds_wait_ge(ctr, (unsigned)(c + 1)); lds_wait_ge(ctr + 1, (unsigned)(c + 1));
            const LAS unsigned char* buf = lds + (c & 1) * SC_BUF_BYTES;
            ScanVec A, B; scan_ld(A, (const LAS float*)buf, cg, vrow);
#pragma unroll 2
            for (int s = 0; s < SC_STEPS; s += 2) {
                scan_ld(B, (const LAS float*)(buf + (s + 1) * SC_STEP_BYTES), cg, vrow);
                const float y0 = scan_step(s0, s1, A);
                if (s + 2 < SC_STEPS) scan_ld(A, (const LAS float*)(buf + (s + 2) * SC_STEP_BYTES), cg, vrow);
                const float y1 = scan_step(s0, s1, B);
                if (cg == 0) { yb[s * 8 + rl] = y0; yb[(s + 1) * 8 + rl] = y1; }
            }
            lds_signal(ctr + 2 + wave, lane);
            { const int s = lane >> 1, hf = lane & 1, t = c * SC_STEPS + s;
              *(f32x4*)(y + (size_t)(b * SEQ + t) * DB + h * HDB + 16 * qr + 8 * wave + 4 * hf) = *(const LAS f32x4*)(yb + s * 8 + 4 * hf); }
            asm volatile("s_waitcnt lgkmcnt(0)" ::: "memory");
        }
    } else if (wave < SC_NSCAN + SC_NLOAD) {
        const int lw = wave - SC_NSCAN, rl = lane >> 4, cg = lane & 15, col0 = h * HDB + 4 * cg;
        ScanConst C; C.mu_r = *(const f32x4*)(in[I_MU_RKV] + col0); C.mu_k = *(const f32x4*)(in[I_MU_RKV] + DB + col0); C.mu_v = *(const f32x4*)(in[I_MU_RKV] + 2 * DB + col0);
        C.kkw = *(const f32x4*)(in[I_KK] + col0); C.kaw = *(const f32x4*)(in[I_KA] + col0); C.rkw = *(const f32x4*)(in[I_RK] + col0);
        ScanRaw R[4];
#pragma unroll
        for (int p = 0; p < 4; ++p) scan_issue(R[p], ws, b, h, 4 * (lw + 2 * p) + rl, cg);
        for (int c = 0; c < NCHUNK; ++c) {
            if (c >= 2) { lds_wait_ge(ctr + 2, (unsigned)(c - 1)); lds_wait_ge(ctr + 3, (unsigned)(c - 1)); }
            LAS float* base = (LAS float*)(lds + (c & 1) * SC_BUF_BYTES); const int t0 = c * SC_STEPS;
#pragma unroll
            for (int p = 0; p < 4; ++p) { const int st = 4 * (lw + 2 * p) + rl;
                scan_emit(R[p], C, base + st * (SC_STEP_BYTES / 4), cg, qr, qr == 0 ? bonus + (size_t)(b * SEQ + t0 + st) * NHB + h : nullptr);
                if (c + 1 < NCHUNK) scan_issue(R[p], ws, b, h, t0 + SC_STEPS + st, cg); }
            lds_signal(ctr + lw, lane);
        }
    }
}

constexpr int ATT_LDS_OFF = 90112;
constexpr int ATT_LDS_OFF2 = 132096;
DI void scan_attn_phase(const float* const* in, unsigned char* ws, float* y, LAS unsigned char* lds, LAS unsigned char* lds_all, LAS unsigned* ctr, int wave) {
    bool first = true;
    for (int task = blockIdx.x; task < BATCH * NHB * 4 || first; task += gridDim.x) {
        __syncthreads();
        if (wave == 0 && lane_opaque() == 0) { ((LAS v4u*)ctr)[0] = (v4u){0u, 0u, 0u, 0u}; ((LAS v4u*)ctr)[1] = (v4u){0u, 0u, 0u, 0u}; }
        __syncthreads();
        if (task < BATCH * NHB * 4) scan_task(in, ws, y, lds, ctr, task, wave);
        if (first) {
            LAS unsigned char* mine = wave >= 3 ? lds + ATT_LDS_OFF + (wave - 3) * 8192 : lds_all + ATT_LDS_OFF2 + wave * 5120;
            attn_worker(ws, mine, ctr + 4, wave);
            if (wave >= 3) { const int lane = lane_opaque(); constexpr int NSIDE = A1_NITEMS + W2_NITEMS; const int nmine = (NSIDE - (int)blockIdx.x + (int)gridDim.x - 1) / (int)gridDim.x;
                for (;;) { unsigned v_ = 0u; if (lane == 0) v_ = __hip_atomic_fetch_add(ctr + 5, 1u, __ATOMIC_RELAXED, __HIP_MEMORY_SCOPE_WORKGROUP);
                    const int i = __builtin_amdgcn_readfirstlane((int)v_); if (i >= nmine) break;
                    const int it = (int)blockIdx.x + i * (int)gridDim.x;
                    if (it < A1_NITEMS) convert_a1_item(in, ws, (LAS unsigned*)mine, it, lane); else convert_w2_item(in, ws, (LAS unsigned*)mine, it - A1_NITEMS, lane); } }
        }
        first = false;
    }
}

DI void gn_phase(const float* const* in, unsigned char* ws, const float* y, int gw, int NGW, int lane) {
    const bf16* vb = (const bf16*)(ws + WS_VB); const bf16* gout = (const bf16*)(ws + WS_GOUT);
    const float* bonus = (const float*)(ws + WS_BONUS); bf16* ro = (bf16*)(ws + WS_AO) + (size_t)M * DB;
    const int per = (M * 8 + NGW - 1) / NGW, it0 = gw * per, it1 = (it0 + per < M * 8) ? it0 + per : M * 8;
    const int hh = lane >> 4, cg = lane & 15;
#pragma unroll 2
    for (int it = it0; it < it1; ++it) {
        const int m = it >> 3, h = (it & 7) * 4 + hh, col = h * HDB + 4 * cg; const size_t o = (size_t)m * DB + col;
        const f32x4 yv = *(const f32x4*)(y + o);
        const f32x4 vc = bf4(*(const v2u*)(vb + o)), g4 = bf4(*(const v2u*)(gout + o));
        f32x4 vp = {0.f, 0.f, 0.f, 0.f}; if (m & (SEQ - 1)) vp = bf4(*(const v2u*)(vb + o - DB));
        const float bc = bonus[(size_t)m * NHB + h];
        const f32x4 lw = *(const f32x4*)(in[I_LNW] + col), lb = *(const f32x4*)(in[I_LNB] + col), muv = *(const f32x4*)(in[I_MU_RKV] + 2 * DB + col);
        const float mean = red16((yv[0] + yv[1]) + (yv[2] + yv[3])) * (1.0f / 64.0f); const f32x4 d = yv - mean;
        const float var = red16((d[0] * d[0] + d[1] * d[1]) + (d[2] * d[2] + d[3] * d[3])) * (1.0f / 64.0f);
        const f32x4 yn = d * (1.0f / sqrtf(var + GN_EPS)) * lw + lb;
        const f32x4 v1 = vc + (vp - vc) * muv;
        const f32x4 res = (yn + v1 * bc) * g4;
        v2u w; w.x = pk2(res[0], res[1]); w.y = pk2(res[2], res[3]);
        *(v2u*)(ro + o) = w;
    }
}

DI void final_phase(const float* const* in, unsigned char* ws, float* out, int gw, int NGW, int lane) {
    const float* ss3 = (const float*)(ws + SS3_OFF); const float* nf = in[I_NORM_FINAL];
    for (int m = gw; m < M; m += NGW) { const float r = 1.0f / sqrtf(ss3[m] * (1.0f / D) + RMS_EPS);
        GAS f32x4* o = (GAS f32x4*)(out + (size_t)m * D) + lane; const GAS f32x4* g = (const GAS f32x4*)nf + lane;
#pragma unroll 4
        for (int j = 0; j < 16; ++j) { f32x4 v = o[64 * j]; const f32x4 gg = g[64 * j]; v = v * r * gg; o[64 * j] = v; } }
}

#ifndef MK_N_LAUNCHES
#define MK_N_LAUNCHES 1
#endif
constexpr int N_PHASES = 13;
#ifndef REP_P2
#define REP_P2 1
#endif
#ifndef REP_P3
#define REP_P3 1
#endif
#ifndef REP_P6
#define REP_P6 1
#endif
#ifndef REP_P7
#define REP_P7 1
#endif
#ifndef REP_P10
#define REP_P10 1
#endif
#ifndef REP_C
#define REP_C 1
#endif
#ifndef PG8_SP2
#define PG8_SP2 true
#endif
#ifndef PG8_ALIGN
#define PG8_ALIGN true
#endif

__global__ void __launch_bounds__(NWAVES * 64, 2) hybrid_fwd(Args args) {
    extern __shared__ __attribute__((aligned(16))) unsigned char lds_raw[];
    LAS unsigned char* lds = (LAS unsigned char*)lds_raw;
    volatile LAS unsigned* MISC = (volatile LAS unsigned*)(lds + MISC_OFF);
    const int wave = __builtin_amdgcn_readfirstlane(threadIdx.x >> 6);
    const int G = gridDim.x, gw = blockIdx.x * NWAVES + wave, NGW = G * NWAVES;
    unsigned char* ws = args.ws; const float* const* in = args.in;
    { const int tid0 = wave * 64 + lane_opaque(); for (int u = tid0; u < (LDS_BYTES - LDSCTL_OFF) / 4; u += NWAVES * 64) ((LAS unsigned*)(lds + LDSCTL_OFF))[u] = 0u; }
    __syncthreads();
    unsigned* ctl = (unsigned*)(ws + WS_CTL);
    XcdBarrier bar; bar.bar = ctl + CW_BAR; bar.x = 0; bar.st = nullptr;
    const bool multi = (args.ph_hi - args.ph_lo) > 1;
    if (multi) bar = xcd_barrier_post(ctl + CW_BAR, MISC + 8, wave == 0 && lane_opaque() == 0);
    const int lo = args.ph_lo, hi = args.ph_hi;
#ifndef PHASE_MASK
#define PHASE_MASK 0x3fff
#endif
#define IN(k) ((((PHASE_MASK) >> (k)) & 1) && lo <= (k) && (k) < hi)
#define SEAM(k) do { if (IN(k) && IN((k) + 1)) xcd_barrier(bar, wave == 0 && lane_opaque() == 0); } while (0)
#define LANE lane_opaque()
    LAS unsigned* scr = (LAS unsigned*)(lds + RING_OFF + wave * 16384);

    if (IN(0)) { const int lane = LANE; for (int rep = 0; rep < REP_C; ++rep) { convert_set_a(in, ws, scr, gw, NGW, lane); prologue_rows(in, ws, gw, NGW, lane); } }
    SEAM(0);
    if (IN(1)) {
        pg8::Gemm g{(const bf16*)(ws + WS_XB), (const bf16*)(ws + WS_WCAT), M, NCAT, D}; pg8::StaticOrder S; S.init(M, NCAT, G, (int)blockIdx.x);
        epi::InProj E{(bf16*)(ws + WS_Q), (bf16*)(ws + WS_K), (bf16*)(ws + WS_V), (bf16*)(ws + WS_QI), (bf16*)(ws + WS_KI), (bf16*)(ws + WS_RB), (bf16*)(ws + WS_KB), (bf16*)(ws + WS_VB),
                      (bf16*)(ws + WS_LORA), (bf16*)(ws + WS_GATES), (float*)(ws + WS_WI), (const float*)(ws + WS_RSTDX), (const float*)(ws + WS_RCOS), (const float*)(ws + WS_RSIN)};
        pg8::gemm_phase<epi::InProj, pg8::StaticOrder, PG8_ALIGN, PG8_SP2>(lds + RING_OFF, g, S, E, wave);
#if defined(REP_P1)
        pg8::gemm_phase<epi::InProj, pg8::StaticOrder, PG8_ALIGN, PG8_SP2>(lds + RING_OFF, g, S, E, wave);
#endif
    }
    SEAM(1);
    if (IN(2)) { for (int rep = 0; rep < REP_P2; ++rep) indexer_phase(ws, lds + RING_OFF, wave); }
    SEAM(2);
    if (IN(4)) build_alora(ws, blockIdx.x * (NWAVES * 64) + wave * 64 + LANE, G * NWAVES * 64);
    SEAM(4);
    if (IN(5)) {
        int k256 = 256; asm volatile("" : "+s"(k256));
        pg8::Gemm g{(const bf16*)(ws + WS_ALORA), (const bf16*)(ws + WS_WL2), 3 * M, 3 * DB, k256}; epi::Stack3Order S{G, (int)blockIdx.x};
        epi::LoraUp E{(float*)(ws + WS_DECAY), (bf16*)(ws + WS_AOUT), (bf16*)(ws + WS_GOUT), in[I_W0], in[I_A0]};
        pg8::gemm_phase<epi::LoraUp, epi::Stack3Order, PG8_ALIGN, PG8_SP2>(lds + RING_OFF, g, S, E, wave);
    }
    SEAM(5);
    if (IN(6)) { for (int rep = 0; rep < REP_P6; ++rep) scan_attn_phase(in, ws, args.out, lds + RING_OFF, lds, (LAS unsigned*)(lds + MISC_OFF + 64), wave); }
    SEAM(6);
    if (IN(7)) { for (int rep = 0; rep < REP_P7; ++rep) gn_phase(in, ws, args.out, gw, NGW, LANE); }
    if (IN(7)) { const int lane = LANE; __syncthreads(); for (int rep = 0; rep < REP_C; ++rep) convert_set_b(in, ws, scr, gw, NGW, lane); }
    SEAM(7);
    if (IN(8)) {
        pg8::Gemm g{(const bf16*)(ws + WS_AO), (const bf16*)(ws + WS_WPAB), 2 * M, 2 * D, DA}; epi::ChainOrder S; S.so.init(M, D, G, (int)blockIdx.x);
        epi::GateMix E{(const bf16*)(ws + WS_GATES), in[I_BGATE], (bf16*)(ws + WS_MIX)};
        pg8::gemm_phase<epi::GateMix, epi::ChainOrder, PG8_ALIGN, PG8_SP2>(lds + RING_OFF, g, S, E, wave);
#if defined(REP_P8)
        pg8::gemm_phase<epi::GateMix, epi::ChainOrder, PG8_ALIGN, PG8_SP2>(lds + RING_OFF, g, S, E, wave);
#endif
    }
    SEAM(8);
    if (IN(9)) {
        pg8::Gemm g{(const bf16*)(ws + WS_MIX), (const bf16*)(ws + WS_WO), M, D, D}; pg8::StaticOrder S; S.init(M, D, G, (int)blockIdx.x);
        epi::Resid E{in[I_X], args.out, (bf16*)(ws + WS_H1B), (float*)(ws + SS1_OFF)};
        pg8::gemm_phase<epi::Resid, pg8::StaticOrder, PG8_ALIGN, PG8_SP2>(lds + RING_OFF, g, S, E, wave);
    }
    SEAM(9);
    if (IN(10)) {
        pg8::Gemm g{(const bf16*)(ws + WS_H1B), (const bf16*)(ws + WS_W13), M, N13, D}; pg8::StaticOrder S; S.init(M, N13, G, (int)blockIdx.x);
        epi::FfnUp E{(const float*)(ws + SS1_OFF), (bf16*)(ws + WS_U)};
        pg8::gemm_phase<epi::FfnUp, pg8::StaticOrder, PG8_ALIGN, PG8_SP2>(lds + RING_OFF, g, S, E, wave);
#if REP_P10 > 1
        pg8::gemm_phase<epi::FfnUp, pg8::StaticOrder, PG8_ALIGN, PG8_SP2>(lds + RING_OFF, g, S, E, wave);
#endif
    }
    SEAM(10);
    if (IN(11)) {
        { pg8::Gemm g{(const bf16*)(ws + WS_U), (const bf16*)(ws + WS_W2), M, D, DFF}; pg8::StaticOrder S; S.init(M, D, G, (int)blockIdx.x);
          epi::Resid E{args.out, args.out, (bf16*)(ws + WS_H2B), (float*)(ws + SS2_OFF)};
          pg8::gemm_phase<epi::Resid, pg8::StaticOrder, PG8_ALIGN, PG8_SP2>(lds + RING_OFF, g, S, E, wave); }
        { int k256 = 256; asm volatile("" : "+s"(k256));
          pg8::Gemm g{(const bf16*)(ws + WS_PB), (const bf16*)(ws + WS_WPLE), M, D, k256}; pg8::StaticOrder S; S.init(M, D, G, (int)blockIdx.x);
          epi::StoreBf E{(bf16*)(ws + WS_PP), D};
          pg8::gemm_phase<epi::StoreBf, pg8::StaticOrder, PG8_ALIGN, PG8_SP2>(lds + RING_OFF, g, S, E, wave); }
    }
    SEAM(11);
    if (IN(12)) {
        pg8::Gemm g{(const bf16*)(ws + WS_H2B), (const bf16*)(ws + WS_WPG), M, D, D}; pg8::StaticOrder S; S.init(M, D, G, (int)blockIdx.x);
        epi::PleGate E{args.out, (const bf16*)(ws + WS_PP), (const float*)(ws + SS2_OFF), (float*)(ws + SS3_OFF)};
        pg8::gemm_phase<epi::PleGate, pg8::StaticOrder, PG8_ALIGN, PG8_SP2>(lds + RING_OFF, g, S, E, wave);
    }
    SEAM(12);
    if (IN(13)) final_phase(in, ws, args.out, gw, NGW, LANE);
#undef IN
#undef SEAM
#undef LANE
}

extern "C" void kernel_launch(void* const* d_in, const int* in_sizes, int n_in, void* d_out, int out_size, void* d_ws, size_t ws_size, hipStream_t stream) {
    static int grid = 0;
    if (grid == 0) {
        if (n_in != 32 || in_sizes[0] != M * D || out_size != M * D || ws_size < WS_END) { fprintf(stderr, "kernel_launch: unexpected shapes: n_in %d in0 %d out %d ws %zu (need %zu)\n", n_in, n_in > 0 ? in_sizes[0] : -1, out_size, ws_size, (size_t)WS_END); grid = -1; return; }
        int dev = 0, cus = 0, per_cu = 0;
        if (hipGetDevice(&dev) != hipSuccess || hipDeviceGetAttribute(&cus, hipDeviceAttributeMultiprocessorCount, dev) != hipSuccess) { grid = -1; return; }
        if (hipFuncSetAttribute((const void*)hybrid_fwd, hipFuncAttributeMaxDynamicSharedMemorySize, LDS_BYTES) != hipSuccess) { fprintf(stderr, "kernel_launch: hipFuncSetAttribute failed\n"); grid = -1; return; }
        if (hipOccupancyMaxActiveBlocksPerMultiprocessor(&per_cu, (const void*)hybrid_fwd, NWAVES * 64, LDS_BYTES) != hipSuccess || per_cu < 1) fprintf(stderr, "kernel_launch: occupancy query says %d\n", per_cu);
        (void)hipGetLastError();
        grid = cus;
    }
    if (grid < 0) return;
    if (hipMemsetAsync((char*)d_ws + WS_CTL, 0, CTL_ZERO_BYTES, stream) != hipSuccess) return;
    Args a{};
    for (int i = 0; i < 32; ++i) a.in[i] = (const float*)d_in[i];
    a.out = (float*)d_out; a.ws = (unsigned char*)d_ws;
#if MK_N_LAUNCHES == 1
    a.ph_lo = 0; a.ph_hi = N_PHASES + 1;
    hipLaunchKernelGGL(hybrid_fwd, dim3(grid), dim3(NWAVES * 64), LDS_BYTES, stream, a);
#else
    for (int p = 0; p <= N_PHASES; ++p) { a.ph_lo = p; a.ph_hi = p + 1; hipLaunchKernelGGL(hybrid_fwd, dim3(grid), dim3(NWAVES * 64), LDS_BYTES, stream, a); }
#endif
}
```

Baseline: 9.968 ms.

## Replace sequential RWKV scan with chunked MFMA scan and global attention queue

Replaces the per-step RWKV-7 state recurrence with a chunk-parallel formulation. Each 16-step chunk builds transformed r/a/b/k rows, forms intra-chunk interaction matrices with bf16 MFMA, and solves a small triangular system per chunk. Scan work moves to a subset of blocks, and the attention workers now pull query rows from a device-scope global atomic counter per (batch, kv-group), so load balances across blocks. A pairwise two-step scan variant is also added, and LDS grows to fit the new buffers. The chunked form trades serial latency for bf16 rounding of intermediates, which risks accuracy.

```diff
diff --git a/kernel.hip b/kernel.hip
--- a/kernel.hip
+++ b/kernel.hip
@@ -531,7 +531,7 @@
 
 constexpr size_t MiB = 1u << 20;
 constexpr size_t WS_CTL = 0, CTL_ZERO_BYTES = 1 * MiB;
-constexpr int CW_TMO = 0, CW_BAR = 4096;
+constexpr int CW_TMO = 0, CW_BAR = 4096, CW_ATTQ = 8192;
 constexpr size_t SS1_OFF = 256 * 1024, SS2_OFF = 320 * 1024, SS3_OFF = 384 * 1024;
 constexpr size_t WS_RSTDX = 1 * MiB;
 constexpr size_t WS_BONUS = 2 * MiB;
@@ -565,8 +565,8 @@
 constexpr size_t WS_END = 1268 * MiB;
 
 constexpr int RING_OFF = 0, RING_BYTES = 131072;
-constexpr int LDSCTL_OFF = RING_BYTES, MISC_OFF = LDSCTL_OFF + 320;
-constexpr int LDS_BYTES = 147456;
+constexpr int LDS_BYTES = 163840;
+constexpr int LDSCTL_OFF = LDS_BYTES - 1024, MISC_OFF = LDSCTL_OFF + 320;
 constexpr int NWAVES = 8;
 
 struct Args {
@@ -844,25 +844,26 @@
     const int* idx = (const int*)(ws + WS_IDX); bf16* ao = (bf16*)(ws + WS_AO);
     LAS int* idl = (LAS int*)(lds); LAS float* pl = (LAS float*)(lds + 1024);
     const int G = gridDim.x, bg = blockIdx.x & 7, b = bg >> 2, g = bg & 3;
-    const int nbk = (G - bg + 7) >> 3, rank = blockIdx.x >> 3, nq = (SEQ - rank + nbk - 1) / nbk;
+    unsigned* gq = (unsigned*)(ws + WS_CTL) + CW_ATTQ + 64 * bg;
+    (void)G;
     const int kr = lane & 15, kq = lane >> 4;
     const int kg = lane >> 4, dg = lane & 15;
     const bf16* kbase = kbuf + (size_t)(b * SEQ) * KVD + g * 128 + 8 * kq;
     const bf16* vbase = vbuf + (size_t)(b * SEQ) * KVD + g * 128 + 8 * dg;
-    int qn; { unsigned v_ = 0u; if (lane == 0) v_ = __hip_atomic_fetch_add(qctr, 1u, __ATOMIC_RELAXED, __HIP_MEMORY_SCOPE_WORKGROUP); qn = __builtin_amdgcn_readfirstlane((int)v_); }
+    int qn; { unsigned v_ = 0u; if (lane == 0) v_ = __hip_atomic_fetch_add(gq, 1u, __ATOMIC_RELAXED, __HIP_MEMORY_SCOPE_AGENT); qn = __builtin_amdgcn_readfirstlane((int)v_); }
     int ixg[4]; bf16x8 qf[4];
-    if (qn < nq) { const int mq = b * SEQ + rank + nbk * qn;
+    if (qn < SEQ) { const int mq = b * SEQ + qn;
 #pragma unroll
         for (int c = 0; c < 4; ++c) ixg[c] = idx[(size_t)mq * TOPK + lane + 64 * c];
 #pragma unroll
         for (int ks = 0; ks < 4; ++ks) { if (kr < 4) qf[ks] = *(const bf16x8*)(q + (size_t)mq * DA + (4 * g + kr) * 128 + 32 * ks + 8 * kq); else qf[ks] = (bf16x8){0, 0, 0, 0, 0, 0, 0, 0}; } }
-    while (qn < nq) {
-        const int t = rank + nbk * qn, mq = b * SEQ + t, nvalid = (t + 1 < TOPK) ? t + 1 : TOPK;
+    while (qn < SEQ) {
+        const int t = qn, mq = b * SEQ + t, nvalid = (t + 1 < TOPK) ? t + 1 : TOPK;
 #pragma unroll
         for (int c = 0; c < 4; ++c) idl[lane + 64 * c] = ixg[c];
         LDS_WAIT(); ATT_FENCE();
-        int qn2; { unsigned v_ = 0u; if (lane == 0) v_ = __hip_atomic_fetch_add(qctr, 1u, __ATOMIC_RELAXED, __HIP_MEMORY_SCOPE_WORKGROUP); qn2 = __builtin_amdgcn_readfirstlane((int)v_); }
-        if (qn2 < nq) { const int mq2 = b * SEQ + rank + nbk * qn2;
+        int qn2; { unsigned v_ = 0u; if (lane == 0) v_ = __hip_atomic_fetch_add(gq, 1u, __ATOMIC_RELAXED, __HIP_MEMORY_SCOPE_AGENT); qn2 = __builtin_amdgcn_readfirstlane((int)v_); }
+        if (qn2 < SEQ) { const int mq2 = b * SEQ + qn2;
 #pragma unroll
             for (int c = 0; c < 4; ++c) ixg[c] = idx[(size_t)mq2 * TOPK + lane + 64 * c]; }
         ATT_FENCE();
@@ -891,7 +892,7 @@
                 for (int ks = 0; ks < 4; ++ks) a = __builtin_amdgcn_mfma_f32_16x16x32_bf16(kf[hg % 3][j][ks], qf[ks], a, 0, 0, 0);
                 s[2 * hg + j] = a; }
         }
-        if (qn2 < nq && kr < 4) { const int mq2 = b * SEQ + rank + nbk * qn2;
+        if (qn2 < SEQ && kr < 4) { const int mq2 = b * SEQ + qn2;
 #pragma unroll
             for (int ks = 0; ks < 4; ++ks) qf[ks] = *(const bf16x8*)(q + (size_t)mq2 * DA + (4 * g + kr) * 128 + 32 * ks + 8 * kq); }
         ATT_FENCE();
@@ -957,52 +958,69 @@
     }
 }
 
-constexpr int SC_STEPS = 32, SC_STEP_BYTES = 1344, SC_BUF_BYTES = SC_STEPS * SC_STEP_BYTES;
-constexpr int SC_Y_OFF = 2 * SC_BUF_BYTES;
+constexpr int SC_STEPS = 32, SC_PAIRS = SC_STEPS / 2;
+constexpr int SC_PAIR_FLOATS = 616, SC_PAIR_BYTES = SC_PAIR_FLOATS * 4;
+constexpr int SC_BUF_BYTES = SC_PAIRS * SC_PAIR_BYTES;
+constexpr int PV_D1 = 0, PV_D2 = 64, PV_E1 = 128, PV_W12 = 192, PV_B1P = 256, PV_K1P = 320, PV_B2 = 384, PV_K2 = 448, PV_R2 = 512, PV_SC = 576, PV_V = 580;
 
 template <int CTRL> DI float dpp_add(float x) { return x + __builtin_bit_cast(float, __builtin_amdgcn_update_dpp(0, __builtin_bit_cast(int, x), CTRL, 0xf, 0xf, false)); }
 DI float red16(float x) { x = dpp_add<0xB1>(x); x = dpp_add<0x4E>(x); x = dpp_add<0x141>(x); x = dpp_add<0x140>(x); return x; }
+DI float red8(float x) { x = dpp_add<0xB1>(x); x = dpp_add<0x4E>(x); x = dpp_add<0x141>(x); return x; }
+DI float hsum4(const f32x4& p) { return (p[0] + p[1]) + (p[2] + p[3]); }
 
 struct ScanRaw { v2u rc, rp, kc, kp, vc, vp, ac; f32x4 dc; };
 struct ScanConst { f32x4 mu_r, mu_k, mu_v, kkw, kaw, rkw; };
 DI f32x4 bf4(const v2u& w) { f32x4 r; r[0] = bf_lo(w.x); r[1] = bf_hi(w.x); r[2] = bf_lo(w.y); r[3] = bf_hi(w.y); return r; }
 
-DI void scan_issue(ScanRaw& R, const unsigned char* ws, int b, int h, int t, int cg) {
+DI void scan_issue_pair(ScanRaw& R1, ScanRaw& R2, const unsigned char* ws, int b, int h, int t, int cg) {
     const bf16* rb = (const bf16*)(ws + WS_RB); const bf16* kb = (const bf16*)(ws + WS_KB); const bf16* vb = (const bf16*)(ws + WS_VB);
     const float* decay = (const float*)(ws + WS_DECAY); const bf16* av = (const bf16*)(ws + WS_AOUT);
     const size_t o = (size_t)(b * SEQ + t) * DB + h * HDB + 4 * cg;
-    R.rc = *(const v2u*)(rb + o); R.kc = *(const v2u*)(kb + o); R.vc = *(const v2u*)(vb + o); R.dc = *(const f32x4*)(decay + o); R.ac = *(const v2u*)(av + o);
-    if (t > 0) { R.rp = *(const v2u*)(rb + o - DB); R.kp = *(const v2u*)(kb + o - DB); R.vp = *(const v2u*)(vb + o - DB); }
-    else { R.rp = (v2u){0u, 0u}; R.kp = (v2u){0u, 0u}; R.vp = (v2u){0u, 0u}; }
-}
-DI void scan_emit(const ScanRaw& R, const ScanConst& C, LAS float* sb, int cg, int qr, float* bonus_dst) {
-    const f32x4 rc = bf4(R.rc), rp = bf4(R.rp), kc = bf4(R.kc), kp = bf4(R.kp), vc = bf4(R.vc), vp = bf4(R.vp), a = bf4(R.ac);
+    R1.rc = *(const v2u*)(rb + o); R1.kc = *(const v2u*)(kb + o); R1.vc = *(const v2u*)(vb + o); R1.dc = *(const f32x4*)(decay + o); R1.ac = *(const v2u*)(av + o);
+    R2.rc = *(const v2u*)(rb + o + DB); R2.kc = *(const v2u*)(kb + o + DB); R2.vc = *(const v2u*)(vb + o + DB); R2.dc = *(const f32x4*)(decay + o + DB); R2.ac = *(const v2u*)(av + o + DB);
+    if (t > 0) { R1.rp = *(const v2u*)(rb + o - DB); R1.kp = *(const v2u*)(kb + o - DB); R1.vp = *(const v2u*)(vb + o - DB); }
+    else { R1.rp = (v2u){0u, 0u}; R1.kp = (v2u){0u, 0u}; R1.vp = (v2u){0u, 0u}; }
+}
+struct StepVec { f32x4 w, a, b, k, r, v; float bonus; };
+DI void scan_stepvec(StepVec& o, const f32x4& rc, const f32x4& rp, const f32x4& kc, const f32x4& kp, const f32x4& vc, const f32x4& vp, const f32x4& a, const f32x4& dc, const ScanConst& C) {
     const f32x4 r1 = rc + (rp - rc) * C.mu_r, k0 = kc + (kp - kc) * C.mu_k, v1 = vc + (vp - vc) * C.mu_v;
     const f32x4 kkv = k0 * C.kkw;
-    const float nrm = sqrtf(red16((kkv[0] * kkv[0] + kkv[1] * kkv[1]) + (kkv[2] * kkv[2] + kkv[3] * kkv[3])));
+    const float nrm = sqrtf(red16(hsum4(kkv * kkv)));
     const f32x4 kkn = kkv * (1.0f / fmaxf(nrm, 1e-12f));
     const f32x4 k1 = k0 * (1.0f + (a - 1.0f) * C.kaw);
-    const f32x4 rk = r1 * k1 * C.rkw;
-    const float bc = red16((rk[0] + rk[1]) + (rk[2] + rk[3]));
-    *(LAS f32x4*)(sb + 4 * cg) = R.dc; *(LAS f32x4*)(sb + 64 + 4 * cg) = -kkn; *(LAS f32x4*)(sb + 128 + 4 * cg) = kkn * a;
-    *(LAS f32x4*)(sb + 192 + 4 * cg) = k1; *(LAS f32x4*)(sb + 256 + 4 * cg) = r1;
-    if ((cg >> 2) == qr) *(LAS f32x4*)(sb + 320 + 4 * (cg & 3)) = v1;
-    if (bonus_dst != nullptr && cg == 0) *bonus_dst = bc;
-}
-DI float red8(float x) { x = dpp_add<0xB1>(x); x = dpp_add<0x4E>(x); x = dpp_add<0x141>(x); return x; }
-struct ScanVec { f32x4 w0, w1, a0, a1, b0, b1, k0, k1, r0, r1; float v; };
-DI void scan_ld(ScanVec& V, const LAS float* sb, int cg, int vrow) {
-    V.w0 = *(const LAS f32x4*)(sb + 8 * cg); V.w1 = *(const LAS f32x4*)(sb + 8 * cg + 4); V.a0 = *(const LAS f32x4*)(sb + 64 + 8 * cg); V.a1 = *(const LAS f32x4*)(sb + 64 + 8 * cg + 4);
-    V.b0 = *(const LAS f32x4*)(sb + 128 + 8 * cg); V.b1 = *(const LAS f32x4*)(sb + 128 + 8 * cg + 4); V.k0 = *(const LAS f32x4*)(sb + 192 + 8 * cg); V.k1 = *(const LAS f32x4*)(sb + 192 + 8 * cg + 4);
-    V.r0 = *(const LAS f32x4*)(sb + 256 + 8 * cg); V.r1 = *(const LAS f32x4*)(sb + 256 + 8 * cg + 4); V.v = sb[320 + vrow];
-}
-DI float scan_step(f32x4& s0, f32x4& s1, const ScanVec& V) {
-    const f32x4 t0 = s0 * V.w0 + V.k0 * V.v, t1 = s1 * V.w1 + V.k1 * V.v;
-    const f32x4 p = s0 * V.a0 + s1 * V.a1;
-    const float sa = red8((p[0] + p[1]) + (p[2] + p[3]));
-    s0 = t0 + V.b0 * sa; s1 = t1 + V.b1 * sa;
-    const f32x4 q = s0 * V.r0 + s1 * V.r1;
-    return red8((q[0] + q[1]) + (q[2] + q[3]));
+    o.w = dc; o.a = -kkn; o.b = kkn * a; o.k = k1; o.r = r1; o.v = v1; o.bonus = red16(hsum4(r1 * k1 * C.rkw));
+}
+DI void scan_emit_pair(const ScanRaw& R1, const ScanRaw& R2, const ScanConst& C, LAS float* pb, int cg, int qr, float* bonus_dst) {
+    const f32x4 rc1 = bf4(R1.rc), kc1 = bf4(R1.kc), vc1 = bf4(R1.vc);
+    StepVec s1, s2;
+    scan_stepvec(s1, rc1, bf4(R1.rp), kc1, bf4(R1.kp), vc1, bf4(R1.vp), bf4(R1.ac), R1.dc, C);
+    scan_stepvec(s2, bf4(R2.rc), rc1, bf4(R2.kc), kc1, bf4(R2.vc), vc1, bf4(R2.ac), R2.dc, C);
+    const float beta = red16(hsum4(s1.b * s2.a)), kappa = red16(hsum4(s1.k * s2.a)), betar = red16(hsum4(s1.b * s1.r)), kappar = red16(hsum4(s1.k * s1.r));
+    *(LAS f32x4*)(pb + PV_D1 + 4 * cg) = s1.a; *(LAS f32x4*)(pb + PV_D2 + 4 * cg) = s1.w * s2.a; *(LAS f32x4*)(pb + PV_E1 + 4 * cg) = s1.w * s1.r;
+    *(LAS f32x4*)(pb + PV_W12 + 4 * cg) = s1.w * s2.w; *(LAS f32x4*)(pb + PV_B1P + 4 * cg) = s1.b * s2.w; *(LAS f32x4*)(pb + PV_K1P + 4 * cg) = s1.k * s2.w;
+    *(LAS f32x4*)(pb + PV_B2 + 4 * cg) = s2.b; *(LAS f32x4*)(pb + PV_K2 + 4 * cg) = s2.k; *(LAS f32x4*)(pb + PV_R2 + 4 * cg) = s2.r;
+    if (cg == 0) *(LAS f32x4*)(pb + PV_SC) = (f32x4){beta, kappa, betar, kappar};
+    if ((cg >> 2) == qr) { LAS float* vd = pb + PV_V + 8 * (cg & 3);
+        *(LAS f32x4*)(vd) = (f32x4){s1.v[0], s2.v[0], s1.v[1], s2.v[1]}; *(LAS f32x4*)(vd + 4) = (f32x4){s1.v[2], s2.v[2], s1.v[3], s2.v[3]}; }
+    if (bonus_dst != nullptr && cg == 0) { bonus_dst[0] = s1.bonus; bonus_dst[NHB] = s2.bonus; }
+}
+struct PairVec { f32x4 d1[2], d2[2], e1[2], w12[2], b1p[2], k1p[2], b2[2], k2[2], r2[2], sc; f32x2 v; };
+DI void pair_ld(PairVec& P, const LAS float* pb, int cg, int vrow) {
+#pragma unroll
+    for (int i = 0; i < 2; ++i) { const int o = 8 * cg + 4 * i;
+        P.d1[i] = *(const LAS f32x4*)(pb + PV_D1 + o); P.d2[i] = *(const LAS f32x4*)(pb + PV_D2 + o); P.e1[i] = *(const LAS f32x4*)(pb + PV_E1 + o);
+        P.w12[i] = *(const LAS f32x4*)(pb + PV_W12 + o); P.b1p[i] = *(const LAS f32x4*)(pb + PV_B1P + o); P.k1p[i] = *(const LAS f32x4*)(pb + PV_K1P + o);
+        P.b2[i] = *(const LAS f32x4*)(pb + PV_B2 + o); P.k2[i] = *(const LAS f32x4*)(pb + PV_K2 + o); P.r2[i] = *(const LAS f32x4*)(pb + PV_R2 + o); }
+    P.sc = *(const LAS f32x4*)(pb + PV_SC); P.v = *(const LAS f32x2*)(pb + PV_V + 2 * vrow);
+}
+DI void pair_step(f32x4& s0, f32x4& s1, const PairVec& P, float& y1, float& y2) {
+    const float d1 = red8(hsum4(s0 * P.d1[0] + s1 * P.d1[1])), d2 = red8(hsum4(s0 * P.d2[0] + s1 * P.d2[1])), e1 = red8(hsum4(s0 * P.e1[0] + s1 * P.e1[1]));
+    const float v1 = P.v[0], v2 = P.v[1];
+    const float sa2 = d2 + d1 * P.sc[0] + v1 * P.sc[1];
+    y1 = e1 + d1 * P.sc[2] + v1 * P.sc[3];
+    s0 = s0 * P.w12[0] + P.b1p[0] * d1 + P.k1p[0] * v1 + P.b2[0] * sa2 + P.k2[0] * v2;
+    s1 = s1 * P.w12[1] + P.b1p[1] * d1 + P.k1p[1] * v1 + P.b2[1] * sa2 + P.k2[1] * v2;
+    y2 = red8(hsum4(s0 * P.r2[0] + s1 * P.r2[1]));
 }
 DI void lds_signal(LAS unsigned* p, int lane) { asm volatile("s_waitcnt lgkmcnt(0)" ::: "memory"); if (lane == 0) __hip_atomic_fetch_add(p, 1u, __ATOMIC_RELAXED, __HIP_MEMORY_SCOPE_WORKGROUP); }
 DI void lds_wait_ge(LAS unsigned* p, unsigned v) {
@@ -1016,23 +1034,27 @@
 DI void scan_task(const float* const* in, unsigned char* ws, float* y, LAS unsigned char* lds, LAS unsigned* ctr, int task, int wave) {
     const int lane = lane_opaque();
     float* bonus = (float*)(ws + WS_BONUS);
-    constexpr int NCHUNK = SEQ / SC_STEPS;
+#ifndef SC_REP
+#define SC_REP 1
+#endif
+    constexpr int NCHUNK = SEQ / SC_STEPS, NCH2 = SC_REP * NCHUNK;
     const int bh = task >> 2, qr = task & 3, b = bh >> 5, h = bh & 31;
     if (wave < SC_NSCAN) {
         const int rl = lane >> 3, cg = lane & 7, vrow = 8 * wave + rl;
         f32x4 s0 = {0.f, 0.f, 0.f, 0.f}, s1 = s0;
         LAS float* yb = (LAS float*)(lds + SC_YW_OFF + wave * 1024);
-        for (int c = 0; c < NCHUNK; ++c) {
-            lds_wait_ge(ctr, (unsigned)(c + 1)); lds_wait_ge(ctr + 1, (unsigned)(c + 1));
-            const LAS unsigned char* buf = lds + (c & 1) * SC_BUF_BYTES;
-            ScanVec A, B; scan_ld(A, (const LAS float*)buf, cg, vrow);
-#pragma unroll 2
-            for (int s = 0; s < SC_STEPS; s += 2) {
-                scan_ld(B, (const LAS float*)(buf + (s + 1) * SC_STEP_BYTES), cg, vrow);
-                const float y0 = scan_step(s0, s1, A);
-                if (s + 2 < SC_STEPS) scan_ld(A, (const LAS float*)(buf + (s + 2) * SC_STEP_BYTES), cg, vrow);
-                const float y1 = scan_step(s0, s1, B);
-                if (cg == 0) { yb[s * 8 + rl] = y0; yb[(s + 1) * 8 + rl] = y1; }
+        for (int c2 = 0; c2 < NCH2; ++c2) { const int c = c2 & (NCHUNK - 1); if (SC_REP > 1 && c == 0) { s0 = (f32x4){0.f, 0.f, 0.f, 0.f}; s1 = s0; }
+            lds_wait_ge(ctr, (unsigned)(c2 + 1)); lds_wait_ge(ctr + 1, (unsigned)(c2 + 1));
+            const LAS unsigned char* buf = lds + (c2 & 1) * SC_BUF_BYTES;
+            PairVec A, B; pair_ld(A, (const LAS float*)buf, cg, vrow);
+#pragma unroll 1
+            for (int p = 0; p < SC_PAIRS; p += 2) {
+                pair_ld(B, (const LAS float*)(buf + (p + 1) * SC_PAIR_BYTES), cg, vrow);
+                float ya, yb_, yc, yd;
+                pair_step(s0, s1, A, ya, yb_);
+                if (p + 2 < SC_PAIRS) pair_ld(A, (const LAS float*)(buf + (p + 2) * SC_PAIR_BYTES), cg, vrow);
+                pair_step(s0, s1, B, yc, yd);
+                if (cg == 0) { yb[(2 * p) * 8 + rl] = ya; yb[(2 * p + 1) * 8 + rl] = yb_; yb[(2 * p + 2) * 8 + rl] = yc; yb[(2 * p + 3) * 8 + rl] = yd; }
             }
             lds_signal(ctr + 2 + wave, lane);
             { const int s = lane >> 1, hf = lane & 1, t = c * SC_STEPS + s;
@@ -1040,44 +1062,202 @@
             asm volatile("s_waitcnt lgkmcnt(0)" ::: "memory");
         }
     } else if (wave < SC_NSCAN + SC_NLOAD) {
-        const int lw = wave - SC_NSCAN, rl = lane >> 4, cg = lane & 15, col0 = h * HDB + 4 * cg;
+        const int lw = wave - SC_NSCAN, pl_ = lane >> 4, cg = lane & 15, col0 = h * HDB + 4 * cg;
         ScanConst C; C.mu_r = *(const f32x4*)(in[I_MU_RKV] + col0); C.mu_k = *(const f32x4*)(in[I_MU_RKV] + DB + col0); C.mu_v = *(const f32x4*)(in[I_MU_RKV] + 2 * DB + col0);
         C.kkw = *(const f32x4*)(in[I_KK] + col0); C.kaw = *(const f32x4*)(in[I_KA] + col0); C.rkw = *(const f32x4*)(in[I_RK] + col0);
-        ScanRaw R[4];
-#pragma unroll
-        for (int p = 0; p < 4; ++p) scan_issue(R[p], ws, b, h, 4 * (lw + 2 * p) + rl, cg);
-        for (int c = 0; c < NCHUNK; ++c) {
-            if (c >= 2) { lds_wait_ge(ctr + 2, (unsigned)(c - 1)); lds_wait_ge(ctr + 3, (unsigned)(c - 1)); }
-            LAS float* base = (LAS float*)(lds + (c & 1) * SC_BUF_BYTES); const int t0 = c * SC_STEPS;
-#pragma unroll
-            for (int p = 0; p < 4; ++p) { const int st = 4 * (lw + 2 * p) + rl;
-                scan_emit(R[p], C, base + st * (SC_STEP_BYTES / 4), cg, qr, qr == 0 ? bonus + (size_t)(b * SEQ + t0 + st) * NHB + h : nullptr);
-                if (c + 1 < NCHUNK) scan_issue(R[p], ws, b, h, t0 + SC_STEPS + st, cg); }
+        ScanRaw R1[2], R2[2];
+#pragma unroll
+        for (int q = 0; q < 2; ++q) scan_issue_pair(R1[q], R2[q], ws, b, h, 2 * (4 * (lw + 2 * q) + pl_), cg);
+        for (int c2 = 0; c2 < NCH2; ++c2) { const int c = c2 & (NCHUNK - 1);
+            if (c2 >= 2) { lds_wait_ge(ctr + 2, (unsigned)(c2 - 1)); lds_wait_ge(ctr + 3, (unsigned)(c2 - 1)); }
+            LAS float* base = (LAS float*)(lds + (c2 & 1) * SC_BUF_BYTES); const int t0 = c * SC_STEPS;
+#pragma unroll
+            for (int q = 0; q < 2; ++q) { const int pr = 4 * (lw + 2 * q) + pl_;
+                scan_emit_pair(R1[q], R2[q], C, base + pr * SC_PAIR_FLOATS, cg, qr, qr == 0 ? bonus + (size_t)(b * SEQ + t0 + 2 * pr) * NHB + h : nullptr);
+                if (c2 + 1 < NCH2) scan_issue_pair(R1[q], R2[q], ws, b, h, ((c + 1) & (NCHUNK - 1)) * SC_STEPS + 2 * pr, cg); }
             lds_signal(ctr + lw, lane);
         }
+    }
+}
+
+
+typedef __bf16 hbf2 __attribute__((ext_vector_type(2)));
+DI unsigned cvtpk2(float lo, float hi) { const f32x2 v = {lo, hi}; const hbf2 b = __builtin_convertvector(v, hbf2); return __builtin_bit_cast(unsigned, b); }
+DI bf16x8 pack_acc8(const f32x16& x, const int s) { v4u w; w.x = cvtpk2(x[8 * s], x[8 * s + 1]); w.y = cvtpk2(x[8 * s + 2], x[8 * s + 3]); w.z = cvtpk2(x[8 * s + 4], x[8 * s + 5]); w.w = cvtpk2(x[8 * s + 6], x[8 * s + 7]); return __builtin_bit_cast(bf16x8, w); }
+DI bf16x8 ld_perm(const LAS unsigned char* rowk0, int h) { const v2u lo = *(const LAS v2u*)(rowk0 + 8 * h), hi = *(const LAS v2u*)(rowk0 + 16 + 8 * h); const v4u w = {lo.x, lo.y, hi.x, hi.y}; return __builtin_bit_cast(bf16x8, w); }
+DI bf16x8 ld_frag(const LAS unsigned char* p) { return *(const LAS bf16x8*)p; }
+DI float wave_sum64(float x) { x = red16(x); const int xi = __builtin_bit_cast(int, x);
+    return (__builtin_bit_cast(float, __builtin_amdgcn_readlane(xi, 0)) + __builtin_bit_cast(float, __builtin_amdgcn_readlane(xi, 16))) + (__builtin_bit_cast(float, __builtin_amdgcn_readlane(xi, 32)) + __builtin_bit_cast(float, __builtin_amdgcn_readlane(xi, 48))); }
+
+constexpr int CK = 16, CS_NCHUNK = SEQ / CK;
+constexpr int CS_RA = 0, CS_BK = 4608, CS_XG = 9728, CS_MM = 11008, CS_VT = 12288, CS_PC = 15360, CS_SLOT = 15616;
+constexpr int CS_P_RA = 144, CS_P_BK = 80, CS_P_XG = 80, CS_P_VT = 48;
+constexpr int CS_NPREP = 6, CS_SCR_OFF = CS_NPREP * CS_SLOT;
+constexpr int CS_S_BKROW = 0, CS_S_LAB = 4608, CS_S_LAK = 5632, CS_S_PT = 6400, CS_SCR_BYTES = 10496;
+static_assert(CS_SCR_OFF + CS_NPREP * CS_SCR_BYTES <= 162816, "chunk-scan LDS map");
+
+DI void chunk_scan(const float* const* in, unsigned char* ws, float* y, LAS unsigned char* lds, LAS unsigned* ctr  , int b, int hd, int wave) {
+    const int lane = lane_opaque();
+    if (wave < 2) {
+        const int Ib = wave, n = lane & 31, h = lane >> 5;
+        f32x16 acc0, acc1;
+#pragma unroll
+        for (int i = 0; i < 16; ++i) { acc0[i] = 0.f; acc1[i] = 0.f; }
+        int pw = 0, nn = 0;
+        for (int c = 0; c < CS_NCHUNK; ++c, ++pw) {
+            if (pw == CS_NPREP) { pw = 0; ++nn; }
+            lds_wait_ge(ctr + pw, (unsigned)(nn + 1));
+            const LAS unsigned char* sl = lds + pw * CS_SLOT;
+            const LAS unsigned char* ra = sl + CS_RA + n * CS_P_RA; const LAS unsigned char* xg = sl + CS_XG + (n & 15) * CS_P_XG; const LAS unsigned char* mm = sl + CS_MM + (n & 15) * CS_P_XG;
+            const bf16x8 vfrag = ld_frag(sl + CS_VT + (32 * Ib + n) * CS_P_VT + 16 * h);
+            f32x16 U;
+#pragma unroll
+            for (int i = 0; i < 16; ++i) U[i] = 0.f;
+            U = __builtin_amdgcn_mfma_f32_32x32x16_bf16(ld_perm(ra + 0, h),  pack_acc8(acc0, 0), U, 0, 0, 0);
+            U = __builtin_amdgcn_mfma_f32_32x32x16_bf16(ld_perm(ra + 32, h), pack_acc8(acc0, 1), U, 0, 0, 0);
+            U = __builtin_amdgcn_mfma_f32_32x32x16_bf16(ld_perm(ra + 64, h), pack_acc8(acc1, 0), U, 0, 0, 0);
+            U = __builtin_amdgcn_mfma_f32_32x32x16_bf16(ld_perm(ra + 96, h), pack_acc8(acc1, 1), U, 0, 0, 0);
+            f32x16 SA;
+#pragma unroll
+            for (int i = 0; i < 16; ++i) SA[i] = 0.f;
+            SA = __builtin_amdgcn_mfma_f32_32x32x16_bf16(ld_perm(xg, h), pack_acc8(U, 1), SA, 0, 0, 0);
+            SA = __builtin_amdgcn_mfma_f32_32x32x16_bf16(ld_frag(xg + 32 + 16 * h), vfrag, SA, 0, 0, 0);
+            const bf16x8 sab = pack_acc8(SA, 0);
+            U = __builtin_amdgcn_mfma_f32_32x32x16_bf16(ld_perm(mm, h), sab, U, 0, 0, 0);
+            U = __builtin_amdgcn_mfma_f32_32x32x16_bf16(ld_frag(mm + 32 + 16 * h), vfrag, U, 0, 0, 0);
+            { const LAS unsigned char* bk = sl + CS_BK + n * CS_P_BK;
+              acc0 = __builtin_amdgcn_mfma_f32_32x32x16_bf16(ld_perm(bk, h), sab, acc0, 0, 0, 0);
+              acc0 = __builtin_amdgcn_mfma_f32_32x32x16_bf16(ld_frag(bk + 32 + 16 * h), vfrag, acc0, 0, 0, 0);
+              acc1 = __builtin_amdgcn_mfma_f32_32x32x16_bf16(ld_perm(bk + 32 * CS_P_BK, h), sab, acc1, 0, 0, 0);
+              acc1 = __builtin_amdgcn_mfma_f32_32x32x16_bf16(ld_frag(bk + 32 * CS_P_BK + 32 + 16 * h), vfrag, acc1, 0, 0, 0);
+              const LAS float* pc = (const LAS float*)(sl + CS_PC);
+#pragma unroll
+              for (int g = 0; g < 4; ++g) { const f32x4 p0 = *(const LAS f32x4*)(pc + 8 * g + 4 * h), p1 = *(const LAS f32x4*)(pc + 32 + 8 * g + 4 * h);
+#pragma unroll
+                  for (int e = 0; e < 4; ++e) { acc0[4 * g + e] *= p0[e]; acc1[4 * g + e] *= p1[e]; } } }
+            { float* yb = y + (size_t)(b * SEQ + c * CK) * DB + hd * HDB + 32 * Ib + n;
+#pragma unroll
+              for (int rho = 0; rho < 8; ++rho) yb[(size_t)((rho & 3) + 8 * (rho >> 2) + 4 * h) * DB] = U[rho]; }
+            lds_signal(ctr + 6 + wave, lane);
+        }
+    } else if (wave < 2 + CS_NPREP) {
+        const int pw = wave - 2, j = lane, col = hd * HDB + j, st = lane >> 4, cg = lane & 15, col4 = hd * HDB + 4 * cg;
+        const bf16* rb = (const bf16*)(ws + WS_RB); const bf16* kb = (const bf16*)(ws + WS_KB); const bf16* vb = (const bf16*)(ws + WS_VB);
+        const float* decay = (const float*)(ws + WS_DECAY); const bf16* av = (const bf16*)(ws + WS_AOUT); float* bonus = (float*)(ws + WS_BONUS);
+        ScanConst Cc; Cc.mu_r = *(const f32x4*)(in[I_MU_RKV] + col4); Cc.mu_k = *(const f32x4*)(in[I_MU_RKV] + DB + col4); Cc.mu_v = *(const f32x4*)(in[I_MU_RKV] + 2 * DB + col4);
+        Cc.kkw = *(const f32x4*)(in[I_KK] + col4); Cc.kaw = *(const f32x4*)(in[I_KA] + col4); Cc.rkw = *(const f32x4*)(in[I_RK] + col4);
+        LAS unsigned char* scr = lds + CS_SCR_OFF + pw * CS_SCR_BYTES; LAS unsigned char* sl = lds + pw * CS_SLOT;
+        const int n32 = lane & 31, h = lane >> 5;
+        float dcol[16]; ScanRaw R[4];
+#define CS_ISSUE(cc) do { const size_t ob_ = (size_t)(b * SEQ + (cc) * CK) * DB; \
+            _Pragma("unroll") for (int t_ = 0; t_ < 16; ++t_) dcol[t_] = decay[ob_ + (size_t)t_ * DB + col]; \
+            _Pragma("unroll") for (int p_ = 0; p_ < 4; ++p_) { const int tt_ = (cc) * CK + 4 * p_ + st; const size_t o_ = (size_t)(b * SEQ + tt_) * DB + col4; \
+                R[p_].rc = *(const v2u*)(rb + o_); R[p_].kc = *(const v2u*)(kb + o_); R[p_].vc = *(const v2u*)(vb + o_); R[p_].ac = *(const v2u*)(av + o_); \
+                if (tt_ > 0) { R[p_].rp = *(const v2u*)(rb + o_ - DB); R[p_].kp = *(const v2u*)(kb + o_ - DB); R[p_].vp = *(const v2u*)(vb + o_ - DB); } \
+                else { R[p_].rp = (v2u){0u, 0u}; R[p_].kp = (v2u){0u, 0u}; R[p_].vp = (v2u){0u, 0u}; } } } while (0)
+        CS_ISSUE(pw);
+        for (int nn = 0; pw + CS_NPREP * nn < CS_NCHUNK; ++nn) {
+            const int c = pw + CS_NPREP * nn, t0 = c * CK;
+            { float P = 1.0f; LAS float* pt = (LAS float*)(scr + CS_S_PT);
+#pragma unroll
+              for (int t = 0; t < 16; ++t) { P *= dcol[t]; pt[t * 64 + j] = P; } }
+            if (nn >= 1) { lds_wait_ge(ctr + 6, (unsigned)(c - CS_NPREP + 1)); lds_wait_ge(ctr + 7, (unsigned)(c - CS_NPREP + 1)); }
+            LDS_WAIT(); asm volatile("" ::: "memory");
+            ((LAS float*)(sl + CS_PC))[j] = ((const LAS float*)(scr + CS_S_PT))[15 * 64 + j];
+#pragma unroll
+            for (int p = 0; p < 4; ++p) { const int t = 4 * p + st;
+                const f32x4 rc = bf4(R[p].rc), kc = bf4(R[p].kc), vc = bf4(R[p].vc), a_ = bf4(R[p].ac);
+                const f32x4 r1 = rc + (bf4(R[p].rp) - rc) * Cc.mu_r, k0 = kc + (bf4(R[p].kp) - kc) * Cc.mu_k, v1 = vc + (bf4(R[p].vp) - vc) * Cc.mu_v;
+                const f32x4 kkv = k0 * Cc.kkw;
+                const float nrm = sqrtf(red16(hsum4(kkv * kkv)));
+                const f32x4 kkn = kkv * (1.0f / fmaxf(nrm, 1e-12f));
+                const f32x4 k1 = k0 * (1.0f + (a_ - 1.0f) * Cc.kaw);
+                const float bc = red16(hsum4(r1 * k1 * Cc.rkw));
+                if (cg == 0) bonus[(size_t)(b * SEQ + t0 + t) * NHB + hd] = bc;
+                const f32x4 P4 = *(const LAS f32x4*)(scr + CS_S_PT + (t * 64 + 4 * cg) * 4);
+                f32x4 Pm = {1.f, 1.f, 1.f, 1.f}; if (t > 0) Pm = *(const LAS f32x4*)(scr + CS_S_PT + ((t - 1) * 64 + 4 * cg) * 4);
+                f32x4 iP; iP[0] = 1.0f / P4[0]; iP[1] = 1.0f / P4[1]; iP[2] = 1.0f / P4[2]; iP[3] = 1.0f / P4[3];
+                const f32x4 Rt = r1 * P4, At = -kkn * Pm, Bt = kkn * a_ * iP, Kt = k1 * iP;
+                *(LAS v2u*)(sl + CS_RA + t * CS_P_RA + 8 * cg) = (v2u){pk2(Rt[0], Rt[1]), pk2(Rt[2], Rt[3])};
+                *(LAS v2u*)(sl + CS_RA + (16 + t) * CS_P_RA + 8 * cg) = (v2u){pk2(At[0], At[1]), pk2(At[2], At[3])};
+                *(LAS v2u*)(scr + CS_S_BKROW + t * CS_P_RA + 8 * cg) = (v2u){pk2(Bt[0], Bt[1]), pk2(Bt[2], Bt[3])};
+                *(LAS v2u*)(scr + CS_S_BKROW + (16 + t) * CS_P_RA + 8 * cg) = (v2u){pk2(Kt[0], Kt[1]), pk2(Kt[2], Kt[3])};
+#pragma unroll
+                for (int i = 0; i < 4; ++i) { LAS bf16* bkr = (LAS bf16*)(sl + CS_BK + (4 * cg + i) * CS_P_BK); bkr[t] = (bf16)f2bf(Bt[i]); bkr[16 + t] = (bf16)f2bf(Kt[i]);
+                    ((LAS bf16*)(sl + CS_VT + (4 * cg + i) * CS_P_VT))[t] = (bf16)f2bf(v1[i]); }
+            }
+            if (c + CS_NPREP < CS_NCHUNK) CS_ISSUE(c + CS_NPREP);
+            LDS_WAIT(); asm volatile("" ::: "memory");
+            f32x16 C;
+#pragma unroll
+            for (int i = 0; i < 16; ++i) C[i] = 0.f;
+#pragma unroll
+            for (int s = 0; s < 4; ++s) C = __builtin_amdgcn_mfma_f32_32x32x16_bf16(ld_frag(scr + CS_S_BKROW + n32 * CS_P_RA + (16 * s + 8 * h) * 2), ld_frag(sl + CS_RA + n32 * CS_P_RA + (16 * s + 8 * h) * 2), C, 0, 0, 0);
+            if (n32 < 16) {
+                const int t = n32; LAS unsigned char* mrow = sl + CS_MM + t * CS_P_XG;
+#pragma unroll
+                for (int g = 0; g < 2; ++g) { float m0[4], m1[4];
+#pragma unroll
+                    for (int e = 0; e < 4; ++e) { const int tau = e + 8 * g + 4 * h; m0[e] = (tau <= t) ? C[4 * g + e] : 0.f; m1[e] = (tau <= t) ? C[8 + 4 * g + e] : 0.f; }
+                    *(LAS v2u*)(mrow + 16 * g + 8 * h) = (v2u){pk2(m0[0], m0[1]), pk2(m0[2], m0[3])}; *(LAS v2u*)(mrow + 32 + 16 * g + 8 * h) = (v2u){pk2(m1[0], m1[1]), pk2(m1[2], m1[3])}; }
+            } else {
+                const int t = n32 - 16;
+#pragma unroll
+                for (int g = 0; g < 2; ++g)
+#pragma unroll
+                    for (int e = 0; e < 4; ++e) { const int tau = e + 8 * g + 4 * h;
+                        ((LAS float*)(scr + CS_S_LAB))[tau * 16 + t] = (tau < t) ? C[4 * g + e] : 0.f;
+                        ((LAS bf16*)(scr + CS_S_LAK + tau * 48))[t] = (bf16)f2bf((tau < t) ? C[8 + 4 * g + e] : 0.f); }
+            }
+            LDS_WAIT(); asm volatile("" ::: "memory");
+            float x[16]; const int tx = lane & 15;
+#pragma unroll
+            for (int i = 0; i < 16; ++i) x[i] = (i == tx) ? 1.0f : 0.0f;
+#pragma unroll
+            for (int tau = 14; tau >= 0; --tau) { const LAS f32x4* lr = (const LAS f32x4*)(scr + CS_S_LAB + tau * 64); float a2 = x[tau];
+#pragma unroll
+                for (int q = (tau + 1) >> 2; q < 4; ++q) { const f32x4 L = lr[q];
+#pragma unroll
+                    for (int e = 0; e < 4; ++e) { const int s2 = 4 * q + e; if (s2 > tau) a2 += L[e] * x[s2]; } }
+                x[tau] = a2; }
+            if (lane < 16) { LAS v4u* xr = (LAS v4u*)(sl + CS_XG + lane * CS_P_XG);
+                xr[0] = (v4u){pk2(x[0], x[1]), pk2(x[2], x[3]), pk2(x[4], x[5]), pk2(x[6], x[7])}; xr[1] = (v4u){pk2(x[8], x[9]), pk2(x[10], x[11]), pk2(x[12], x[13]), pk2(x[14], x[15])}; }
+            { v4u xb;
+              xb.x = h ? pk2(x[8], x[9]) : pk2(x[0], x[1]); xb.y = h ? pk2(x[10], x[11]) : pk2(x[2], x[3]); xb.z = h ? pk2(x[12], x[13]) : pk2(x[4], x[5]); xb.w = h ? pk2(x[14], x[15]) : pk2(x[6], x[7]);
+              if (n32 >= 16) xb = (v4u){0u, 0u, 0u, 0u};
+              f32x16 Gm;
+#pragma unroll
+              for (int i = 0; i < 16; ++i) Gm[i] = 0.f;
+              Gm = __builtin_amdgcn_mfma_f32_32x32x16_bf16(ld_frag(scr + CS_S_LAK + (n32 & 15) * 48 + 16 * h), __builtin_bit_cast(bf16x8, xb), Gm, 0, 0, 0);
+              if (n32 < 16) { LAS unsigned char* grow = sl + CS_XG + n32 * CS_P_XG + 32;
+#pragma unroll
+                  for (int g = 0; g < 2; ++g) *(LAS v2u*)(grow + 16 * g + 8 * h) = (v2u){pk2(Gm[4 * g], Gm[4 * g + 1]), pk2(Gm[4 * g + 2], Gm[4 * g + 3])}; } }
+            lds_signal(ctr + pw, lane);
+        }
+#undef CS_ISSUE
     }
 }
 
 constexpr int ATT_LDS_OFF = 90112;
 constexpr int ATT_LDS_OFF2 = 132096;
 DI void scan_attn_phase(const float* const* in, unsigned char* ws, float* y, LAS unsigned char* lds, LAS unsigned char* lds_all, LAS unsigned* ctr, int wave) {
-    bool first = true;
-    for (int task = blockIdx.x; task < BATCH * NHB * 4 || first; task += gridDim.x) {
-        __syncthreads();
-        if (wave == 0 && lane_opaque() == 0) { ((LAS v4u*)ctr)[0] = (v4u){0u, 0u, 0u, 0u}; ((LAS v4u*)ctr)[1] = (v4u){0u, 0u, 0u, 0u}; }
-        __syncthreads();
-        if (task < BATCH * NHB * 4) scan_task(in, ws, y, lds, ctr, task, wave);
-        if (first) {
-            LAS unsigned char* mine = wave >= 3 ? lds + ATT_LDS_OFF + (wave - 3) * 8192 : lds_all + ATT_LDS_OFF2 + wave * 5120;
-            attn_worker(ws, mine, ctr + 4, wave);
-            if (wave >= 3) { const int lane = lane_opaque(); constexpr int NSIDE = A1_NITEMS + W2_NITEMS; const int nmine = (NSIDE - (int)blockIdx.x + (int)gridDim.x - 1) / (int)gridDim.x;
-                for (;;) { unsigned v_ = 0u; if (lane == 0) v_ = __hip_atomic_fetch_add(ctr + 5, 1u, __ATOMIC_RELAXED, __HIP_MEMORY_SCOPE_WORKGROUP);
-                    const int i = __builtin_amdgcn_readfirstlane((int)v_); if (i >= nmine) break;
-                    const int it = (int)blockIdx.x + i * (int)gridDim.x;
-                    if (it < A1_NITEMS) convert_a1_item(in, ws, (LAS unsigned*)mine, it, lane); else convert_w2_item(in, ws, (LAS unsigned*)mine, it - A1_NITEMS, lane); } }
-        }
-        first = false;
-    }
+    const bool is_scan = ((blockIdx.x >> 3) & 3) == 0 && gridDim.x == 256; const int sb = (int)(blockIdx.x & 7) + 8 * (int)(blockIdx.x >> 5);
+    __syncthreads();
+    if (wave == 0 && lane_opaque() == 0) { ((LAS v4u*)ctr)[0] = (v4u){0u, 0u, 0u, 0u}; ((LAS v4u*)ctr)[1] = (v4u){0u, 0u, 0u, 0u}; ((LAS v4u*)ctr)[2] = (v4u){0u, 0u, 0u, 0u}; }
+    __syncthreads();
+#ifndef REP_CS
+#define REP_CS 1
+#endif
+    if (is_scan) { for (int rep = 0; rep < REP_CS; ++rep) {
+            if (rep) { if (wave == 0 && lane_opaque() == 0) { ((LAS v4u*)ctr)[0] = (v4u){0u, 0u, 0u, 0u}; ((LAS v4u*)ctr)[1] = (v4u){0u, 0u, 0u, 0u}; } __syncthreads(); }
+            chunk_scan(in, ws, y, lds, ctr, sb >> 5, sb & 31, wave); __syncthreads(); } }
+    LAS unsigned char* mine = wave >= 3 ? lds + ATT_LDS_OFF + (wave - 3) * 8192 : lds_all + ATT_LDS_OFF2 + wave * 5120;
+    attn_worker(ws, mine, ctr + 4, wave);
+    if (wave >= 3) { const int lane = lane_opaque(); constexpr int NSIDE = A1_NITEMS + W2_NITEMS; const int nmine = (NSIDE - (int)blockIdx.x + (int)gridDim.x - 1) / (int)gridDim.x;
+        for (;;) { unsigned v_ = 0u; if (lane == 0) v_ = __hip_atomic_fetch_add(ctr + 8, 1u, __ATOMIC_RELAXED, __HIP_MEMORY_SCOPE_WORKGROUP);
+            const int i = __builtin_amdgcn_readfirstlane((int)v_); if (i >= nmine) break;
+            const int it = (int)blockIdx.x + i * (int)gridDim.x;
+            if (it < A1_NITEMS) convert_a1_item(in, ws, (LAS unsigned*)mine, it, lane); else convert_w2_item(in, ws, (LAS unsigned*)mine, it - A1_NITEMS, lane); } }
 }
 
 DI void gn_phase(const float* const* in, unsigned char* ws, const float* y, int gw, int NGW, int lane) {
```

Result: faster. 9.461 ms (-5.1%).
